# Kernel tuning notes

Measured on AMD Instinct MI355X. Metric: run time of the kernel, lower is better.

## Reference

```python
"""Hybrid decoder trunk: 4 interleaved layers (MLA, RWKV-7, MLA, RWKV-7), each a single SiLU-gated mixer sub-layer with a 4-head memory cross-attention head group.

Inputs:  x (BATCH, SEQ, D_MODEL) float32, mem (BATCH, 256, D_MODEL) float32,
         positions (BATCH, SEQ) int32 plus per-layer parameters.
Output:  (BATCH, SEQ, D_MODEL) float32, after the final RMSNorm.
"""
import jax
import jax.numpy as jnp
from jax import lax

D_MODEL = 1024
BATCH = 4
SEQ = 8192
DEPTH = 4

N_MEM = 256
X_HEADS = 4
X_HEAD_DIM = 128
X_WIDTH = X_HEADS * X_HEAD_DIM
MLA_HEADS = 12
QK_NOPE = 128
QK_ROPE = 64
V_HEAD = 128
Q_LORA = 384
KV_LORA = 256
ROPE_THETA = 10000.0
MIX_WIDTH = MLA_HEADS * V_HEAD
INNER = MIX_WIDTH + X_WIDTH
RWKV_HEAD = 64
RWKV_HEADS = MIX_WIDTH // RWKV_HEAD
DECAY_LORA = 64
ICLR_LORA = 64
GN_EPS = 64e-5
NORM_EPS = 1e-6
Q_BLOCK = 128
N_MIXERS = 2
N_MLA = (DEPTH + 1) // 2
N_RWKV = DEPTH // 2
MLA_IN = Q_LORA + KV_LORA + QK_ROPE + X_WIDTH + INNER
RWKV_SHIFT = 3 * MIX_WIDTH + DECAY_LORA + ICLR_LORA
RWKV_IN = RWKV_SHIFT + X_WIDTH + INNER


def split_cols(u, sizes):
    out, start = [], 0
    for n in sizes:
        out.append(u[..., start:start + n])
        start += n
    return out


def rmsnorm(x, g):
    xf = x.astype(jnp.float32)
    y = xf * lax.rsqrt(jnp.mean(xf * xf, axis=-1, keepdims=True) + NORM_EPS)
    return (y * g.astype(jnp.float32)).astype(x.dtype)


def rope_tables(positions):
    inv_freq = ROPE_THETA ** (-jnp.arange(0, QK_ROPE, 2, dtype=jnp.float32) / QK_ROPE)
    ang = positions.astype(jnp.float32)[..., None] * inv_freq
    return jnp.cos(ang), jnp.sin(ang)


def apply_rope(x, cos, sin):
    cos = cos.astype(x.dtype)
    sin = sin.astype(x.dtype)
    x1, x2 = x[..., 0::2], x[..., 1::2]
    return jnp.stack([x1 * cos - x2 * sin, x1 * sin + x2 * cos], axis=-1).reshape(x.shape)


def causal_block_attention(q_nope, q_rope, k_nope, k_rope, v):
    B, S, H, _ = q_nope.shape
    n_blocks = S // Q_BLOCK
    scale = (QK_NOPE + QK_ROPE) ** -0.5
    key_idx = jnp.arange(S)

    def to_blocks(t):
        return jnp.moveaxis(t.reshape(B, n_blocks, Q_BLOCK, *t.shape[2:]), 1, 0)

    def one_block(args):
        qn, qr, blk = args
        s = (jnp.einsum('bqhd,bkhd->bhqk', qn, k_nope)
             + jnp.einsum('bqhr,bkr->bhqk', qr, k_rope)).astype(jnp.float32) * scale
        q_idx = blk * Q_BLOCK + jnp.arange(Q_BLOCK)
        s = jnp.where(key_idx[None, :] <= q_idx[:, None], s, -jnp.inf)
        p = jax.nn.softmax(s, axis=-1).astype(v.dtype)
        return jnp.einsum('bhqk,bkhd->bqhd', p, v)

    out = lax.map(one_block, (to_blocks(q_nope), to_blocks(q_rope), jnp.arange(n_blocks)))
    return jnp.moveaxis(out, 0, 1).reshape(B, S, H * V_HEAD)


def mla_mixer(c_q, c_kv, k_rope_raw, cos, sin, q_norm_g, kv_norm_g, w_uq, w_ukv):
    B, S, _ = c_q.shape
    q = (rmsnorm(c_q, q_norm_g) @ w_uq).reshape(B, S, MLA_HEADS, QK_NOPE + QK_ROPE)
    q_nope = q[..., :QK_NOPE]
    q_rope = apply_rope(q[..., QK_NOPE:], cos[:, :, None, :], sin[:, :, None, :])
    kv = (rmsnorm(c_kv, kv_norm_g) @ w_ukv).reshape(B, S, MLA_HEADS, QK_NOPE + V_HEAD)
    k_nope, v = kv[..., :QK_NOPE], kv[..., QK_NOPE:]
    k_rope = apply_rope(k_rope_raw, cos, sin)
    return causal_block_attention(q_nope, q_rope, k_nope, k_rope, v)


def rwkv7_scan(r, w, k, v, kk, a):
    B, S, H, N = r.shape

    def step(state, inp):
        r_t, w_t, k_t, v_t, kk_t, a_t = inp
        sa = jnp.einsum('bhvk,bhk->bhv', state, -kk_t)
        state = (state * w_t[:, :, None, :]
                 + sa[..., None] * (kk_t * a_t)[:, :, None, :]
                 + v_t[..., None] * k_t[:, :, None, :])
        return state, jnp.einsum('bhvk,bhk->bhv', state, r_t)

    xs = tuple(jnp.moveaxis(t, 1, 0) for t in (r, w, k, v, kk, a))
    _, y = lax.scan(step, jnp.zeros((B, H, N, N), jnp.float32), xs)
    return jnp.moveaxis(y, 0, 1)


def rwkv7_mixer(u_shift, mu, w0, w2, a0, a2, k_k, k_a, r_k, gn_w, gn_b):
    B, S, _ = u_shift.shape
    f32 = jnp.float32
    u = u_shift.astype(f32)
    u_prev = jnp.pad(u[:, :-1], ((0, 0), (1, 0), (0, 0)))
    u = u + (u_prev - u) * mu.astype(f32)
    r, k, v, wd, ad = split_cols(u, (MIX_WIDTH, MIX_WIDTH, MIX_WIDTH, DECAY_LORA, ICLR_LORA))
    w = -jax.nn.softplus(-(w0.astype(f32) + jnp.tanh(wd) @ w2.astype(f32))) - 0.5
    decay = jnp.exp(-jnp.exp(w))
    a = jax.nn.sigmoid(a0.astype(f32) + ad @ a2.astype(f32))

    def heads(t):
        return t.reshape(B, S, RWKV_HEADS, RWKV_HEAD)

    kk = heads(k * k_k.astype(f32))
    kk = kk / jnp.maximum(jnp.linalg.norm(kk, axis=-1, keepdims=True), 1e-12)
    k = k * (1.0 + (a - 1.0) * k_a.astype(f32))
    r, decay, k, v, a = heads(r), heads(decay), heads(k), heads(v), heads(a)
    y = rwkv7_scan(r, decay, k, v, kk, a)
    mean = jnp.mean(y, axis=-1, keepdims=True)
    var = jnp.mean(jnp.square(y - mean), axis=-1, keepdims=True)
    y = (y - mean) * lax.rsqrt(var + GN_EPS)
    y = y * gn_w.astype(f32).reshape(RWKV_HEADS, RWKV_HEAD) + gn_b.astype(f32).reshape(RWKV_HEADS, RWKV_HEAD)
    bonus = jnp.sum(r * k * r_k.astype(f32).reshape(RWKV_HEADS, RWKV_HEAD), axis=-1, keepdims=True) * v
    return (y + bonus).reshape(B, S, MIX_WIDTH).astype(u_shift.dtype)


def memory_attention(q, mem_k, mem_v):
    B, S = q.shape[:2]
    s = jnp.einsum('bshd,bmhd->bhsm', q, mem_k).astype(jnp.float32) * X_HEAD_DIM ** -0.5
    p = jax.nn.softmax(s, axis=-1).astype(mem_v.dtype)
    return jnp.einsum('bhsm,bmhd->bshd', p, mem_v).reshape(B, S, X_WIDTH)


def setup_inputs(seed: int = 0) -> dict:
    key = jax.random.key(seed)
    ks = iter(jax.random.split(key, 32))

    def nrm(shape, scale):
        return scale * jax.random.normal(next(ks), shape, jnp.float32)

    def gain(shape):
        return 1.0 + nrm(shape, 0.02)

    def unif(shape, lo, hi):
        return jax.random.uniform(next(ks), shape, jnp.float32, lo, hi)

    x = nrm((BATCH, SEQ, D_MODEL), 1.0)
    mem = nrm((BATCH, N_MEM, D_MODEL), 1.0)
    offset = jax.random.randint(next(ks), (BATCH, 1), 0, 4096, dtype=jnp.int32)
    positions = (offset + jnp.arange(SEQ, dtype=jnp.int32)[None, :]).astype(jnp.int32)
    return {
        'x': x,
        'mem': mem,
        'positions': positions,
        'norm_g': gain((DEPTH, D_MODEL)),
        'mem_norm_g': gain((DEPTH, D_MODEL)),
        'w_mem_kv': nrm((DEPTH, D_MODEL, 2 * X_WIDTH), D_MODEL ** -0.5),
        'w_in_mla': nrm((N_MLA, D_MODEL, MLA_IN), D_MODEL ** -0.5),
        'mla_q_norm_g': gain((N_MLA, Q_LORA)),
        'mla_kv_norm_g': gain((N_MLA, KV_LORA)),
        'mla_w_uq': nrm((N_MLA, Q_LORA, MLA_HEADS * (QK_NOPE + QK_ROPE)), Q_LORA ** -0.5),
        'mla_w_ukv': nrm((N_MLA, KV_LORA, MLA_HEADS * (QK_NOPE + V_HEAD)), KV_LORA ** -0.5),
        'w_in_rwkv': nrm((N_RWKV, D_MODEL, RWKV_IN), D_MODEL ** -0.5),
        'rwkv_mu': unif((N_RWKV, RWKV_SHIFT), 0.0, 1.0),
        'rwkv_w0': unif((N_RWKV, MIX_WIDTH), -6.0, -1.0),
        'rwkv_w2': nrm((N_RWKV, DECAY_LORA, MIX_WIDTH), 0.1 * DECAY_LORA ** -0.5),
        'rwkv_a0': nrm((N_RWKV, MIX_WIDTH), 0.1),
        'rwkv_a2': nrm((N_RWKV, ICLR_LORA, MIX_WIDTH), 0.1 * ICLR_LORA ** -0.5),
        'rwkv_k_k': 0.85 + nrm((N_RWKV, MIX_WIDTH), 0.02),
        'rwkv_k_a': gain((N_RWKV, MIX_WIDTH)),
        'rwkv_r_k': nrm((N_RWKV, MIX_WIDTH), 0.1),
        'rwkv_gn_w': gain((N_RWKV, MIX_WIDTH)),
        'rwkv_gn_b': nrm((N_RWKV, MIX_WIDTH), 0.02),
        'w_out': nrm((DEPTH, INNER, D_MODEL), INNER ** -0.5),
        'final_g': gain((D_MODEL,)),
    }


def reference(x, mem, positions, norm_g, mem_norm_g, w_mem_kv, w_in_mla, mla_q_norm_g,
              mla_kv_norm_g, mla_w_uq, mla_w_ukv, w_in_rwkv, rwkv_mu, rwkv_w0, rwkv_w2,
              rwkv_a0, rwkv_a2, rwkv_k_k, rwkv_k_a, rwkv_r_k, rwkv_gn_w, rwkv_gn_b,
              w_out, final_g):
    B, S, _ = x.shape
    M = mem.shape[1]
    cos, sin = rope_tables(positions)
    for i in range(DEPTH):
        h = rmsnorm(x, norm_g[i])
        m = rmsnorm(mem, mem_norm_g[i])
        mem_k, mem_v = split_cols(m @ w_mem_kv[i], (X_WIDTH, X_WIDTH))
        mem_k = mem_k.reshape(B, M, X_HEADS, X_HEAD_DIM)
        mem_v = mem_v.reshape(B, M, X_HEADS, X_HEAD_DIM)
        j = i // N_MIXERS
        if i % N_MIXERS == 0:
            u = h @ w_in_mla[j]
            c_q, c_kv, k_rope_raw, q_mem, gate = split_cols(
                u, (Q_LORA, KV_LORA, QK_ROPE, X_WIDTH, INNER))
            mix = mla_mixer(c_q, c_kv, k_rope_raw, cos, sin, mla_q_norm_g[j],
                            mla_kv_norm_g[j], mla_w_uq[j], mla_w_ukv[j])
        else:
            u = h @ w_in_rwkv[j]
            u_shift, q_mem, gate = split_cols(u, (RWKV_SHIFT, X_WIDTH, INNER))
            mix = rwkv7_mixer(u_shift, rwkv_mu[j], rwkv_w0[j], rwkv_w2[j], rwkv_a0[j],
                              rwkv_a2[j], rwkv_k_k[j], rwkv_k_a[j], rwkv_r_k[j],
                              rwkv_gn_w[j], rwkv_gn_b[j])
        mem_out = memory_attention(q_mem.reshape(B, S, X_HEADS, X_HEAD_DIM), mem_k, mem_v)
        y = jnp.concatenate([mix, mem_out], axis=-1) * jax.nn.silu(gate)
        x = x + y @ w_out[i]
    return rmsnorm(x, final_g)
```

## Files before the change

### kernel.hip

```cpp
#include <hip/hip_runtime.h>
#include <hip/hip_cooperative_groups.h>
#include <cstdio>
#include <cstring>
namespace cg = cooperative_groups;

#define PROBE_MASK 0
#define EXTRA_SYNCS 0
#define HYP1 0
#define HYP2 0
#ifndef MULTI_LAUNCH
#define MULTI_LAUNCH 0
#endif

#define DI __device__ __forceinline__
typedef unsigned short u16;
typedef __attribute__((ext_vector_type(8))) short bf16x8;
typedef __attribute__((ext_vector_type(16))) float f32x16;
typedef __attribute__((ext_vector_type(2))) __bf16 bf2_t;
typedef __attribute__((ext_vector_type(2))) float f2_t;
typedef __attribute__((ext_vector_type(4))) unsigned u32x4;
typedef __attribute__((ext_vector_type(2))) unsigned u32x2;
#define MFMA32(a, b, c) __builtin_amdgcn_mfma_f32_32x32x16_bf16((a), (b), (c), 0, 0, 0)

constexpr int SEQ = 8192, TC = 16384;
constexpr int LDU_M = 3264, LDU_R = 7296;
constexpr int M_CQ = 0, M_CKV = 384, M_KR = 640, M_QM = 704, M_GATE = 1216;
constexpr int R_R = 0, R_K = 1536, R_V = 3072, R_WD = 4608, R_AD = 4672, R_QM = 4736, R_GATE = 5248;
constexpr int SHIFTW = 4736;

constexpr size_t OFF_WT_MEMKV = 0;
constexpr size_t OFF_WT_INMLA = OFF_WT_MEMKV + 4ull * 1024 * 1024 * 2;
constexpr size_t OFF_WT_UQ    = OFF_WT_INMLA + 2ull * 3328 * 1024 * 2;
constexpr size_t OFF_WT_UKV   = OFF_WT_UQ + 2ull * 2304 * 384 * 2;
constexpr size_t OFF_WT_INRW  = OFF_WT_UKV + 2ull * 3072 * 256 * 2;
constexpr size_t OFF_WT_OUT   = OFF_WT_INRW + 2ull * 7296 * 1024 * 2;
constexpr size_t OFF_MEMH     = OFF_WT_OUT + 4ull * 1024 * 2048 * 2;
constexpr size_t OFF_MEMK     = OFF_MEMH + 4ull * 1024 * 1024 * 2;
constexpr size_t OFF_MEMVT    = OFF_MEMK + 4ull * 4 * 4 * 256 * 128 * 2;
constexpr size_t OFF_COS      = OFF_MEMVT + 4ull * 4 * 4 * 256 * 128 * 2;
constexpr size_t OFF_SIN      = OFF_COS + 32768ull * 32 * 4;
constexpr size_t OFF_CNT      = OFF_SIN + 32768ull * 32 * 4;
constexpr size_t OFF_BAR      = OFF_CNT + 256;
constexpr size_t OFF_STATE    = OFF_BAR + 256;
constexpr size_t OFF_BND      = OFF_STATE + 96ull * 4096 * 4;
constexpr size_t OFF_H        = OFF_BND + 4ull * 4736 * 2 + 128;
constexpr size_t OFF_R        = OFF_H + 16384ull * 1024 * 2;
constexpr size_t OFF_U        = OFF_R;
constexpr size_t OFF_Q        = OFF_R + 16384ull * 3264 * 2;
constexpr size_t OFF_K        = OFF_Q + 2ull * 12 * 8192 * 192 * 2;
constexpr size_t OFF_VT       = OFF_K + 2ull * 12 * 8192 * 192 * 2;
constexpr size_t OFF_YR       = OFF_R + 16384ull * 7296 * 2;
constexpr size_t OFF_BV       = OFF_YR + 16384ull * 1536 * 2;
constexpr size_t OFF_ST       = OFF_BV + 16384ull * 1536 * 2;
constexpr size_t OFF_BS       = OFF_ST + 16384ull * 24 * 4 * 4;
constexpr size_t WS_NEED      = OFF_BS + 16384ull * 24 * 4;

constexpr int SMEM_BYTES = 110592;

struct Params {
  const float *x, *mem; const int* pos;
  const float *norm_g, *mem_norm_g, *w_mem_kv, *w_in_mla, *q_norm_g, *kv_norm_g, *w_uq, *w_ukv, *w_in_rwkv;
  const float *mu, *w0, *w2, *a0, *a2, *k_k, *k_a, *r_k, *gn_w, *gn_b, *w_out, *final_g;
  float* out; char* ws;
};

DI int otid() { int t = threadIdx.x; asm volatile("" : "+v"(t)); return t; }
DI float bf2f(unsigned v) { return __uint_as_float(v << 16); }
DI unsigned pack2(float a, float b) { f2_t v = {a, b}; bf2_t r = __builtin_convertvector(v, bf2_t); return __builtin_bit_cast(unsigned, r); }
DI u16 f2bf(float a) { return (u16)(pack2(a, 0.f) & 0xffffu); }
DI float ex2(float x) { return __builtin_amdgcn_exp2f(x); }
DI float fexp(float x) { return __builtin_amdgcn_exp2f(x * 1.4426950408889634f); }
DI float frcp(float x) { return __builtin_amdgcn_rcpf(x); }
DI float silu(float g) { return g * frcp(1.f + fexp(-g)); }
DI float wave_sum(float v) { for (int o = 32; o > 0; o >>= 1) v += __shfl_xor(v, o); return v; }
DI int crow(int reg, int h) { return (reg & 3) + 8 * (reg >> 2) + 4 * h; }
DI float dppf(float x, const int ctrl_sel) {
  int xi;
  if (ctrl_sel == 0) xi = __builtin_amdgcn_update_dpp(0, __float_as_int(x), 0xB1, 0xf, 0xf, true);
  else if (ctrl_sel == 1) xi = __builtin_amdgcn_update_dpp(0, __float_as_int(x), 0x4E, 0xf, 0xf, true);
  else xi = __builtin_amdgcn_update_dpp(0, __float_as_int(x), 0x141, 0xf, 0xf, true);
  return __int_as_float(xi);
}
DI float red4(float x) { x += dppf(x, 0); x += dppf(x, 1); return x; }
DI float red8(float x) { x += dppf(x, 0); x += dppf(x, 1); x += dppf(x, 2); return x; }
DI int gtok(bool rw, int c, int lr) { return rw ? ((lr >> 12) * 8192 + c * 4096 + (lr & 4095)) : (c * 16384 + lr); }
DI void unpack8(const uint4& v, float* f) {
  f[0] = bf2f(v.x & 0xffffu); f[1] = bf2f(v.x >> 16); f[2] = bf2f(v.y & 0xffffu); f[3] = bf2f(v.y >> 16);
  f[4] = bf2f(v.z & 0xffffu); f[5] = bf2f(v.z >> 16); f[6] = bf2f(v.w & 0xffffu); f[7] = bf2f(v.w >> 16);
}
DI uint4 pack8(const float* f) { uint4 v; v.x = pack2(f[0], f[1]); v.y = pack2(f[2], f[3]); v.z = pack2(f[4], f[5]); v.w = pack2(f[6], f[7]); return v; }

DI void transpose_tile(const float* __restrict__ src, u16* __restrict__ dst, int K, int N, int tk, int tn, int drow, float* tile) {
  const int tid = otid();
  __syncthreads();
#pragma unroll
  for (int i = 0; i < 4; ++i) {
    int kr = (tid >> 4) + 16 * i, nc = (tid & 15) * 4;
    float4 v = *(const float4*)(src + (size_t)(tk * 64 + kr) * N + tn * 64 + nc);
    tile[kr * 65 + nc] = v.x; tile[kr * 65 + nc + 1] = v.y; tile[kr * 65 + nc + 2] = v.z; tile[kr * 65 + nc + 3] = v.w;
  }
  __syncthreads();
#pragma unroll
  for (int i = 0; i < 2; ++i) {
    int n = (tid >> 3) + 32 * i, kc = (tid & 7) * 8;
    float f[8];
#pragma unroll
    for (int e = 0; e < 8; ++e) f[e] = tile[(kc + e) * 65 + n];
    *(uint4*)(dst + (size_t)(drow + n) * K + tk * 64 + kc) = pack8(f);
  }
}

DI void rms_row_bf16(const float* __restrict__ src, const float* __restrict__ g, u16* __restrict__ dst, int lane) {
  float4 v[4]; float ss = 0.f;
#pragma unroll
  for (int i = 0; i < 4; ++i) { v[i] = *(const float4*)(src + i * 256 + lane * 4); ss += v[i].x * v[i].x + v[i].y * v[i].y + v[i].z * v[i].z + v[i].w * v[i].w; }
  ss = wave_sum(ss);
  float rs = rsqrtf(ss * (1.f / 1024.f) + 1e-6f);
#pragma unroll
  for (int i = 0; i < 4; ++i) {
    float4 gg = *(const float4*)(g + i * 256 + lane * 4);
    uint2 o; o.x = pack2(v[i].x * rs * gg.x, v[i].y * rs * gg.y); o.y = pack2(v[i].z * rs * gg.z, v[i].w * rs * gg.w);
    *(uint2*)(dst + i * 256 + lane * 4) = o;
  }
}

DI void phase_prep(const Params& p, char* smem) {
  const int tid = otid(), G = gridDim.x, bid = blockIdx.x;
  char* ws = p.ws;
  if (bid == 0 && tid < 64) ((int*)(ws + OFF_CNT))[tid] = 0;
  float* tile = (float*)smem;
  for (int g0 = bid; g0 < 9168; g0 += G) {
    int g = g0;
    const float* src = nullptr; u16* dst = nullptr; int K = 0, N = 0; size_t dstr = 0; bool ukv = false;
    if (g < 1024) { src = p.w_mem_kv; dst = (u16*)(ws + OFF_WT_MEMKV); K = 1024; N = 1024; dstr = 1024ull * 1024; }
    else if ((g -= 1024) < 1632) { src = p.w_in_mla; dst = (u16*)(ws + OFF_WT_INMLA); K = 1024; N = 3264; dstr = 3328ull * 1024; }
    else if ((g -= 1632) < 432) { src = p.w_uq; dst = (u16*)(ws + OFF_WT_UQ); K = 384; N = 2304; dstr = 2304ull * 384; }
    else if ((g -= 432) < 384) { src = p.w_ukv; dst = (u16*)(ws + OFF_WT_UKV); K = 256; N = 3072; dstr = 3072ull * 256; ukv = true; }
    else if ((g -= 384) < 3648) { src = p.w_in_rwkv; dst = (u16*)(ws + OFF_WT_INRW); K = 1024; N = 7296; dstr = 7296ull * 1024; }
    else { g -= 3648; src = p.w_out; dst = (u16*)(ws + OFF_WT_OUT); K = 2048; N = 1024; dstr = 1024ull * 2048; }
    int ntn = N >> 6, per = (K >> 6) * ntn;
    int m = g / per, t = g - m * per;
    int tk = t / ntn, tn = t - tk * ntn;
    int drow = tn * 64;
    if (ukv) { const int hd = drow >> 8, dd = drow & 255; drow = (dd < 128) ? (hd * 128 + dd) : (1536 + hd * 128 + dd - 128); }
    transpose_tile(src + (size_t)m * K * N, dst + (size_t)m * dstr, K, N, tk, tn, drow, tile);
  }
  for (int i = bid * 256 + tid; i < 2 * 64 * 1024 / 8; i += G * 256) {
    int m = i / (64 * 1024 / 8), r = i - m * (64 * 1024 / 8);
    uint4 z; z.x = z.y = z.z = z.w = 0u;
    *(uint4*)((u16*)(ws + OFF_WT_INMLA) + (size_t)m * 3328 * 1024 + 3264ull * 1024 + (size_t)r * 8) = z;
  }
  float* cs = (float*)(ws + OFF_COS); float* sn = (float*)(ws + OFF_SIN);
  for (int i = bid * 256 + tid; i < 32768 * 32; i += G * 256) {
    int tk = i >> 5, pi = i & 31;
    float inv_freq = (float)exp2(-(double)(2 * pi) / 64.0 * 13.287712379549449);
    float ang = (float)p.pos[tk] * inv_freq;
    double rev = (double)ang * 0.15915494309189535;
    float fr = (float)(rev - rint(rev));
    cs[i] = __builtin_amdgcn_cosf(fr); sn[i] = __builtin_amdgcn_sinf(fr);
  }
  const int w = tid >> 6, lane = tid & 63;
  for (int row = bid * 4 + w; row < 4096; row += G * 4) {
    int L = row >> 10, m = row & 1023;
    rms_row_bf16(p.mem + (size_t)m * 1024, p.mem_norm_g + L * 1024, (u16*)(ws + OFF_MEMH) + (size_t)row * 1024, lane);
  }
}

DI void phase_norm(const Params& p, int L, int c) {
  const int tid = otid(), w = tid >> 6, lane = tid & 63;
  const bool rw = L & 1;
  const float* xs = (L == 0) ? p.x : p.out;
  u16* H = (u16*)(p.ws + OFF_H);
  for (int lr = blockIdx.x * 4 + w; lr < TC; lr += gridDim.x * 4) {
    int gt = gtok(rw, c, lr);
    rms_row_bf16(xs + (size_t)gt * 1024, p.norm_g + L * 1024, H + (size_t)lr * 1024, lane);
  }
}

DI void phase_final_norm(const Params& p) {
  const int tid = otid(), w = tid >> 6, lane = tid & 63;
  for (int row = blockIdx.x * 4 + w; row < 32768; row += gridDim.x * 4) {
    float* xr = p.out + (size_t)row * 1024;
    float4 v[4]; float ss = 0.f;
#pragma unroll
    for (int i = 0; i < 4; ++i) { v[i] = *(const float4*)(xr + i * 256 + lane * 4); ss += v[i].x * v[i].x + v[i].y * v[i].y + v[i].z * v[i].z + v[i].w * v[i].w; }
    ss = wave_sum(ss);
    float rs = rsqrtf(ss * (1.f / 1024.f) + 1e-6f);
#pragma unroll
    for (int i = 0; i < 4; ++i) {
      float4 gg = *(const float4*)(p.final_g + i * 256 + lane * 4);
      float4 o; o.x = v[i].x * rs * gg.x; o.y = v[i].y * rs * gg.y; o.z = v[i].z * rs * gg.z; o.w = v[i].w * rs * gg.w;
      *(float4*)(xr + i * 256 + lane * 4) = o;
    }
  }
}

template <int TJ, bool SWAP, class Epi>
DI void gemm_phase(const u16* __restrict__ A, size_t strideAz, int lda, const u16* __restrict__ Bt, size_t strideBz, int ldb,
                   int Z, int Mt, int Nt, int GM, int K, char* smem, const Epi& epi) {
  constexpr int BN = 64 * TJ;
  constexpr int NB = BN / 32;
  const int tid = otid(), w = tid >> 6, lane = tid & 63, r = lane & 31, h = lane >> 5;
  const int wm = w >> 1, wn = w & 1;
  u16* As = (u16*)smem;
  u16* Bs = As + 2 * 256 * 72;
  const int G = gridDim.x, per = Mt * Nt, total = Z * per;
  const int lrow = tid >> 3, lcc = (tid & 7) * 8;
  const int nk = K >> 6;
  for (int base = 0; base < total; base += G) {
    const int t = blockIdx.x;
    const int q = base + (((G & 7) == 0) ? ((t & 7) * (G >> 3) + (t >> 3)) : t);
    if (q >= total) continue;
    const int z = q / per, qq = q - z * per;
    const int grp = qq / (GM * Nt), within = qq - grp * GM * Nt;
    const int mt = grp * GM + (within % GM), nt = within / GM;
    const int mta = (HYP1 && epi.dry) ? 0 : mt, nta = (HYP1 && epi.dry) ? 0 : nt;
    const u16* Ag = A + z * strideAz + (size_t)(mta * 256 + lrow) * lda + lcc;
    const u16* Bg = Bt + z * strideBz + (size_t)(nta * BN + lrow) * ldb + lcc;
    u32x4 ra[8], rb[NB];
    f32x16 acc[4][TJ];
#pragma unroll
    for (int i = 0; i < 4; ++i)
#pragma unroll
      for (int j = 0; j < TJ; ++j)
#pragma unroll
        for (int e = 0; e < 16; ++e) acc[i][j][e] = 0.f;
    __syncthreads();
#pragma unroll
    for (int i = 0; i < 8; ++i) ra[i] = *(const u32x4*)(Ag + (size_t)(32 * i) * lda);
#pragma unroll
    for (int i = 0; i < NB; ++i) rb[i] = *(const u32x4*)(Bg + (size_t)(32 * i) * ldb);
#pragma unroll
    for (int i = 0; i < 8; ++i) *(u32x4*)(As + (lrow + 32 * i) * 72 + lcc) = ra[i];
#pragma unroll
    for (int i = 0; i < NB; ++i) *(u32x4*)(Bs + (lrow + 32 * i) * 72 + lcc) = rb[i];
#pragma unroll
    for (int i = 0; i < 8; ++i) ra[i] = *(const u32x4*)(Ag + (size_t)(32 * i) * lda + 64);
#pragma unroll
    for (int i = 0; i < NB; ++i) rb[i] = *(const u32x4*)(Bg + (size_t)(32 * i) * ldb + 64);
    __syncthreads();
    for (int kt2 = 0; kt2 < nk; kt2 += 2) {
#pragma unroll
      for (int u = 0; u < 2; ++u) {
        const int kt = kt2 + u;
        const u16* as = As + u * 256 * 72 + (128 * wm + r) * 72 + 8 * h;
        const u16* bs = Bs + u * BN * 72 + (32 * TJ * wn + r) * 72 + 8 * h;
        bf16x8 af[2][4], bfr[2][TJ];
#pragma unroll
        for (int i = 0; i < 4; ++i) af[0][i] = *(const bf16x8*)(as + (32 * i) * 72);
#pragma unroll
        for (int j = 0; j < TJ; ++j) bfr[0][j] = *(const bf16x8*)(bs + (32 * j) * 72);
#pragma unroll
        for (int ks = 0; ks < 4; ++ks) {
          if (ks < 3) {
#pragma unroll
            for (int i = 0; i < 4; ++i) af[(ks + 1) & 1][i] = *(const bf16x8*)(as + (32 * i) * 72 + 16 * (ks + 1));
#pragma unroll
            for (int j = 0; j < TJ; ++j) bfr[(ks + 1) & 1][j] = *(const bf16x8*)(bs + (32 * j) * 72 + 16 * (ks + 1));
          }
          __builtin_amdgcn_sched_barrier(0);
#pragma unroll
          for (int i = 0; i < 4; ++i)
#pragma unroll
            for (int j = 0; j < TJ; ++j)
              acc[i][j] = SWAP ? MFMA32(bfr[ks & 1][j], af[ks & 1][i], acc[i][j]) : MFMA32(af[ks & 1][i], bfr[ks & 1][j], acc[i][j]);
          if (ks == 0 && !(HYP2 && epi.dry)) {
            if (kt + 1 < nk) {
              u16* ad = As + (u ^ 1) * 256 * 72; u16* bd = Bs + (u ^ 1) * BN * 72;
#pragma unroll
              for (int i = 0; i < 8; ++i) *(u32x4*)(ad + (lrow + 32 * i) * 72 + lcc) = ra[i];
#pragma unroll
              for (int i = 0; i < NB; ++i) *(u32x4*)(bd + (lrow + 32 * i) * 72 + lcc) = rb[i];
            }
            if (kt + 2 < nk) {
#pragma unroll
              for (int i = 0; i < 8; ++i) ra[i] = *(const u32x4*)(Ag + (size_t)(32 * i) * lda + (kt + 2) * 64);
#pragma unroll
              for (int i = 0; i < NB; ++i) rb[i] = *(const u32x4*)(Bg + (size_t)(32 * i) * ldb + (kt + 2) * 64);
            }
          }
          __builtin_amdgcn_sched_barrier(0);
        }
        __syncthreads();
      }
    }
#pragma unroll
    for (int i = 0; i < 4; ++i)
#pragma unroll
      for (int j = 0; j < TJ; ++j) {
        if (SWAP) epi(z, mt * 256 + 128 * wm + 32 * i + r, nt * BN + 32 * TJ * wn + 32 * j, h, acc[i][j]);
        else epi(z, mt * 256 + 128 * wm + 32 * i, nt * BN + 32 * TJ * wn + 32 * j + r, h, acc[i][j]);
      }
  }
}

struct EpiStoreBf16 {
  u16* C; int ldc; int ncols; bool dry;
  DI void operator()(int z, int row, int colbase, int h, const f32x16& a) const {
    if (dry) return;
#pragma unroll
    for (int g = 0; g < 4; ++g) {
      const int col = colbase + 8 * g + 4 * h;
      if (col < ncols) {
        u32x2 pk = {pack2(a[4 * g], a[4 * g + 1]), pack2(a[4 * g + 2], a[4 * g + 3])};
        *(u32x2*)(C + (size_t)row * ldc + col) = pk;
      }
    }
  }
};
struct EpiResid {
  const float* xin; float* xout; bool rw; int c; bool dry;
  DI void operator()(int z, int row, int colbase, int h, const f32x16& a) const {
    if (dry) return;
    const size_t o = (size_t)gtok(rw, c, row) * 1024 + colbase + 4 * h;
#pragma unroll
    for (int g = 0; g < 4; ++g) {
      float4 v = *(const float4*)(xin + o + 8 * g);
      v.x += a[4 * g]; v.y += a[4 * g + 1]; v.z += a[4 * g + 2]; v.w += a[4 * g + 3];
      *(float4*)(xout + o + 8 * g) = v;
    }
  }
};
struct EpiUQ {
  u16* Q; const float* cs; const float* sn; int c; bool dry;
  DI void operator()(int z, int row, int colbase, int h, const f32x16& a) const {
    if (dry) return;
    const int head = colbase / 192, db = colbase - head * 192;
    const int lb = row >> 13, s = row & 8191;
    u16* qp = Q + ((size_t)(lb * 12 + head) * 8192 + s) * 192 + db + 4 * h;
    const size_t ti = (size_t)(c * 16384 + row) * 32;
#pragma unroll
    for (int g = 0; g < 4; ++g) {
      float v0 = a[4 * g], v1 = a[4 * g + 1], v2 = a[4 * g + 2], v3 = a[4 * g + 3];
      if (db >= 128) {
        const int pi = (db - 128 + 8 * g + 4 * h) >> 1;
        const float2 cc = *(const float2*)(cs + ti + pi), ss = *(const float2*)(sn + ti + pi);
        const float o0 = v0 * cc.x - v1 * ss.x, o1 = v0 * ss.x + v1 * cc.x;
        const float o2 = v2 * cc.y - v3 * ss.y, o3 = v2 * ss.y + v3 * cc.y;
        v0 = o0; v1 = o1; v2 = o2; v3 = o3;
      }
      u32x2 pk = {pack2(v0, v1), pack2(v2, v3)};
      *(u32x2*)(qp + 8 * g) = pk;
    }
  }
};
struct EpiUK {
  u16* Kb; bool dry;
  DI void operator()(int z, int row, int colbase, int h, const f32x16& a) const {
    if (dry) return;
    const int head = colbase >> 7, db = colbase & 127;
    const int lb = row >> 13, s = row & 8191;
    u16* kp = Kb + ((size_t)(lb * 12 + head) * 8192 + s) * 192 + db + 4 * h;
#pragma unroll
    for (int g = 0; g < 4; ++g) {
      u32x2 pk = {pack2(a[4 * g], a[4 * g + 1]), pack2(a[4 * g + 2], a[4 * g + 3])};
      *(u32x2*)(kp + 8 * g) = pk;
    }
  }
};
struct EpiUV {
  u16* Vt; bool dry;
  DI void operator()(int z, int rowbase, int col, int h, const f32x16& a) const {
    if (dry) return;
    const int head = col >> 7, d = col & 127;
#pragma unroll
    for (int g = 0; g < 4; ++g) {
      int lr = rowbase + 8 * g + 4 * h; int lb = lr >> 13, s = lr & 8191;
      u32x2 pk = {pack2(a[4 * g], a[4 * g + 1]), pack2(a[4 * g + 2], a[4 * g + 3])};
      *(u32x2*)(Vt + ((size_t)(lb * 12 + head) * 128 + d) * 8192 + s) = pk;
    }
  }
};
struct EpiMemKV {
  u16* MK; u16* MVt; bool dry;
  DI void operator()(int z, int rowbase, int col, int h, const f32x16& a) const {
    if (col < 512) {
      const int xh = col >> 7, d = col & 127;
#pragma unroll
      for (int e = 0; e < 16; ++e) {
        int m = rowbase + crow(e, h); int b = m >> 8, mi = m & 255;
        MK[((size_t)((z * 4 + b) * 4 + xh) * 256 + mi) * 128 + d] = f2bf(a[e]);
      }
    } else {
      const int n = col - 512, xh = n >> 7, d = n & 127;
#pragma unroll
      for (int g = 0; g < 4; ++g) {
        int m = rowbase + 8 * g + 4 * h; int b = m >> 8, mi = m & 255;
        uint2 pk; pk.x = pack2(a[4 * g], a[4 * g + 1]); pk.y = pack2(a[4 * g + 2], a[4 * g + 3]);
        *(uint2*)(MVt + ((size_t)((z * 4 + b) * 4 + xh) * 128 + d) * 256 + mi) = pk;
      }
    }
  }
};

DI void phase_kvprep(const Params& p, int L, int c) {
  const int tid = otid(), w = tid >> 6, lane = tid & 63;
  const int j = L >> 1;
  u16* U = (u16*)(p.ws + OFF_U); u16* Kb = (u16*)(p.ws + OFF_K);
  const float* cs = (const float*)(p.ws + OFF_COS); const float* sn = (const float*)(p.ws + OFF_SIN);
  for (int lr = blockIdx.x * 4 + w; lr < TC; lr += gridDim.x * 4) {
    u16* row = U + (size_t)lr * LDU_M;
    float fq[8], fk[8]; float sq = 0.f, sk = 0.f;
    if (lane < 48) { uint4 v = *(const uint4*)(row + M_CQ + lane * 8); unpack8(v, fq);
#pragma unroll
      for (int e = 0; e < 8; ++e) sq += fq[e] * fq[e]; }
    if (lane < 32) { uint4 v = *(const uint4*)(row + M_CKV + lane * 8); unpack8(v, fk);
#pragma unroll
      for (int e = 0; e < 8; ++e) sk += fk[e] * fk[e]; }
    sq = wave_sum(sq); sk = wave_sum(sk);
    float rq = rsqrtf(sq * (1.f / 384.f) + 1e-6f), rk = rsqrtf(sk * (1.f / 256.f) + 1e-6f);
    if (lane < 48) {
      const float* g = p.q_norm_g + j * 384 + lane * 8;
#pragma unroll
      for (int e = 0; e < 8; ++e) fq[e] = fq[e] * rq * g[e];
      *(uint4*)(row + M_CQ + lane * 8) = pack8(fq);
    }
    if (lane < 32) {
      const float* g = p.kv_norm_g + j * 256 + lane * 8;
#pragma unroll
      for (int e = 0; e < 8; ++e) fk[e] = fk[e] * rk * g[e];
      *(uint4*)(row + M_CKV + lane * 8) = pack8(fk);
    }
    if (lane < 8) {
      float f[8], o[8]; uint4 v = *(const uint4*)(row + M_KR + lane * 8); unpack8(v, f);
      int gt = c * 16384 + lr;
#pragma unroll
      for (int i = 0; i < 4; ++i) {
        float cc = cs[gt * 32 + lane * 4 + i], ss = sn[gt * 32 + lane * 4 + i];
        o[2 * i] = f[2 * i] * cc - f[2 * i + 1] * ss; o[2 * i + 1] = f[2 * i] * ss + f[2 * i + 1] * cc;
      }
      uint4 pk = pack8(o);
      int lb = lr >> 13, s = lr & 8191;
#pragma unroll
      for (int hd = 0; hd < 12; ++hd) *(uint4*)(Kb + ((size_t)(lb * 12 + hd) * 8192 + s) * 192 + 128 + lane * 8) = pk;
    }
  }
}

template <int DQK>
DI void attn_item(const u16* __restrict__ Qp, int ldq, const u16* __restrict__ Kp, const u16* __restrict__ Vtp, int ldv,
                  int nkt, int q0, bool causal, float c, u16* Yp, int ldy, char* smem, bool dry) {
  constexpr int KLD = DQK + 8;
  constexpr int NKC = DQK * 64 / 8 / 256;
  constexpr int NKS = DQK / 16;
  constexpr int CPR = DQK / 8;
  u16* Ks = (u16*)smem;
  u16* Vs = Ks + 64 * KLD;
  const int tid = otid(), w = tid >> 6, lane = tid & 63, r = lane & 31, h = lane >> 5;
  bf16x8 qf[NKS];
  {
    const u16* qrow = Qp + (size_t)(32 * w + r) * ldq + 8 * h;
#pragma unroll
    for (int ks = 0; ks < NKS; ++ks) qf[ks] = *(const bf16x8*)(qrow + 16 * ks);
  }
  f32x16 o[4];
#pragma unroll
  for (int dt = 0; dt < 4; ++dt)
#pragma unroll
    for (int e = 0; e < 16; ++e) o[dt][e] = 0.f;
  float m = -INFINITY, l = 0.f;
  u32x4 kst[NKC], vst[4];
  const int vd = tid >> 3, vc8 = tid & 7;
  {
#pragma unroll
    for (int i = 0; i < NKC; ++i) kst[i] = *(const u32x4*)(Kp + (size_t)(tid + 256 * i) * 8);
#pragma unroll
    for (int i = 0; i < 4; ++i) vst[i] = *(const u32x4*)(Vtp + (size_t)(vd + 32 * i) * ldv + vc8 * 8);
  }
  const int qmin = q0 + 32 * w;
  for (int kt = 0; kt < nkt; ++kt) {
    __syncthreads();
#pragma unroll
    for (int i = 0; i < NKC; ++i) { int id = tid + 256 * i; int row = id / CPR, cc = id - row * CPR; *(u32x4*)(Ks + row * KLD + cc * 8) = kst[i]; }
#pragma unroll
    for (int i = 0; i < 4; ++i) {
      u16* dst = Vs + (vd + 32 * i) * 72 + 16 * (vc8 >> 1) + 4 * (vc8 & 1);
      u32x2 lo = {vst[i].x, vst[i].y}, hi = {vst[i].z, vst[i].w};
      *(u32x2*)dst = lo; *(u32x2*)(dst + 8) = hi;
    }
    __syncthreads();
    if (kt + 1 < nkt) {
      const u16* kg = Kp + (size_t)(kt + 1) * 64 * DQK;
#pragma unroll
      for (int i = 0; i < NKC; ++i) kst[i] = *(const u32x4*)(kg + (size_t)(tid + 256 * i) * 8);
#pragma unroll
      for (int i = 0; i < 4; ++i) vst[i] = *(const u32x4*)(Vtp + (size_t)(vd + 32 * i) * ldv + (kt + 1) * 64 + vc8 * 8);
    }
    if (causal && kt * 64 > qmin + 31) continue;
    f32x16 s0, s1;
#pragma unroll
    for (int e = 0; e < 16; ++e) { s0[e] = 0.f; s1[e] = 0.f; }
    {
      const u16* k0 = Ks + r * KLD + 8 * h;
#pragma unroll
      for (int ks = 0; ks < NKS; ++ks) {
        bf16x8 a0 = *(const bf16x8*)(k0 + 16 * ks), a1 = *(const bf16x8*)(k0 + 32 * KLD + 16 * ks);
        s0 = MFMA32(a0, qf[ks], s0); s1 = MFMA32(a1, qf[ks], s1);
      }
    }
    if (causal && kt * 64 + 63 > qmin) {
      const int qi = qmin + r;
#pragma unroll
      for (int e = 0; e < 16; ++e) {
        int key = kt * 64 + crow(e, h);
        if (key > qi) s0[e] = -INFINITY;
        if (key + 32 > qi) s1[e] = -INFINITY;
      }
    }
    float mx = fmaxf(s0[0], s1[0]);
#pragma unroll
    for (int e = 1; e < 16; ++e) mx = fmaxf(mx, fmaxf(s0[e], s1[e]));
    mx = fmaxf(mx, __shfl_xor(mx, 32));
    if (__builtin_amdgcn_ballot_w64((mx - m) * c > 8.f) != 0ull) {
      const float mn = fmaxf(m, mx);
      const float alpha = ex2((m - mn) * c);
      m = mn;
      l *= alpha;
#pragma unroll
      for (int dt = 0; dt < 4; ++dt)
#pragma unroll
        for (int e = 0; e < 16; ++e) o[dt][e] *= alpha;
    }
    const float mc = m * c;
    float ps = 0.f;
#pragma unroll
    for (int e = 0; e < 16; ++e) { s0[e] = ex2(fmaf(s0[e], c, -mc)); s1[e] = ex2(fmaf(s1[e], c, -mc)); ps += s0[e] + s1[e]; }
    l += ps;
    bf16x8 pf[4];
    {
      u32x4 t;
      t.x = pack2(s0[0], s0[1]); t.y = pack2(s0[2], s0[3]); t.z = pack2(s0[4], s0[5]); t.w = pack2(s0[6], s0[7]); pf[0] = __builtin_bit_cast(bf16x8, t);
      t.x = pack2(s0[8], s0[9]); t.y = pack2(s0[10], s0[11]); t.z = pack2(s0[12], s0[13]); t.w = pack2(s0[14], s0[15]); pf[1] = __builtin_bit_cast(bf16x8, t);
      t.x = pack2(s1[0], s1[1]); t.y = pack2(s1[2], s1[3]); t.z = pack2(s1[4], s1[5]); t.w = pack2(s1[6], s1[7]); pf[2] = __builtin_bit_cast(bf16x8, t);
      t.x = pack2(s1[8], s1[9]); t.y = pack2(s1[10], s1[11]); t.z = pack2(s1[12], s1[13]); t.w = pack2(s1[14], s1[15]); pf[3] = __builtin_bit_cast(bf16x8, t);
    }
    {
      const u16* v0 = Vs + r * 72 + 8 * h;
#pragma unroll
      for (int kk = 0; kk < 4; ++kk)
#pragma unroll
        for (int dt = 0; dt < 4; ++dt) {
          bf16x8 a = *(const bf16x8*)(v0 + (32 * dt) * 72 + 16 * kk);
          o[dt] = MFMA32(a, pf[kk], o[dt]);
        }
    }
  }
  const float lt = l + __shfl_xor(l, 32);
  const float inv = 1.f / lt;
  if (dry) return;
  u16* yrow = Yp + (size_t)(32 * w + r) * ldy;
#pragma unroll
  for (int dt = 0; dt < 4; ++dt)
#pragma unroll
    for (int g = 0; g < 4; ++g) {
      const int d = 32 * dt + 8 * g + 4 * h;
      uint2 gv = *(const uint2*)(yrow + d);
      float g0 = bf2f(gv.x & 0xffffu), g1 = bf2f(gv.x >> 16), g2 = bf2f(gv.y & 0xffffu), g3 = bf2f(gv.y >> 16);
      uint2 ov;
      ov.x = pack2(o[dt][4 * g] * inv * silu(g0), o[dt][4 * g + 1] * inv * silu(g1));
      ov.y = pack2(o[dt][4 * g + 2] * inv * silu(g2), o[dt][4 * g + 3] * inv * silu(g3));
      *(uint2*)(yrow + d) = ov;
    }
}

DI void memattn_item(const Params& p, int L, int c, int item, char* smem, bool dry) {
  const bool rw = L & 1;
  const int ldu = rw ? LDU_R : LDU_M, oq = rw ? R_QM : M_QM, og = rw ? R_GATE : M_GATE;
  const int tile = item >> 2, xh = item & 3;
  const int b = gtok(rw, c, tile * 128) >> 13;
  u16* U = (u16*)(p.ws + OFF_U);
  const u16* MK = (const u16*)(p.ws + OFF_MEMK) + (size_t)((L * 4 + b) * 4 + xh) * 256 * 128;
  const u16* MV = (const u16*)(p.ws + OFF_MEMVT) + (size_t)((L * 4 + b) * 4 + xh) * 128 * 256;
  attn_item<128>(U + (size_t)tile * 128 * ldu + oq + xh * 128, ldu, MK, MV, 256, 4, 0, false,
                 0.08838834764831845f * 1.4426950408889634f, U + (size_t)tile * 128 * ldu + og + 1536 + xh * 128, ldu, smem, dry);
}

DI void phase_attn(const Params& p, int L, int c, char* smem, int* s_item, bool dry) {
  int* cnt = (int*)(p.ws + OFF_CNT) + (L * 2 + c) + (dry ? 8 : 0);
  u16* U = (u16*)(p.ws + OFF_U);
  const u16* Q = (const u16*)(p.ws + OFF_Q); const u16* Kb = (const u16*)(p.ws + OFF_K); const u16* Vt = (const u16*)(p.ws + OFF_VT);
  for (;;) {
    __syncthreads();
    if (otid() == 0) *s_item = atomicAdd(cnt, 1);
    __syncthreads();
    const int item = *s_item;
    if (item >= 1536 + 512) break;
    if (item < 1536) {
      const int qt = 63 - item / 24, bh = item % 24;
      const int lb = bh / 12, head = bh - lb * 12;
      const int q0 = qt * 128;
      attn_item<192>(Q + ((size_t)(lb * 12 + head) * 8192 + q0) * 192, 192, Kb + (size_t)(lb * 12 + head) * 8192 * 192,
                     Vt + (size_t)(lb * 12 + head) * 128 * 8192, 8192, 2 * (qt + 1), q0, true,
                     0.07216878364870323f * 1.4426950408889634f,
                     U + (size_t)(lb * 8192 + q0) * LDU_M + M_GATE + head * 128, LDU_M, smem, dry);
    } else {
      memattn_item(p, L, c, item - 1536, smem, dry);
    }
  }
}

DI void scan_item(const Params& p, int L, int c, int item, char* smem, bool dry) {
  const int tid = otid(), w = tid >> 6, lane = tid & 63, r = lane & 31, h = lane >> 5;
  const int j = L >> 1;
  const int b = item / 48, rem = item - b * 48, head = rem >> 1, half = rem & 1;
  float* PA  = (float*)smem;
  float* LO  = PA;
  float* Vst = PA + 32 * 5 * 64;
  float* Yst = Vst + 32 * 32;
  float* PRM = Yst + 32 * 32;
  float* BON = PRM + 10 * 64;
  u16* A1  = (u16*)(BON + 32);
  u16* W2t = A1 + 2 * 32 * 72;
  const u16* U = (const u16*)(p.ws + OFF_U);
  const u16* BND = (const u16*)(p.ws + OFF_BND);
  u16* YR = (u16*)(p.ws + OFF_YR); u16* BV = (u16*)(p.ws + OFF_BV);
  float* ST = (float*)(p.ws + OFF_ST); float* BS = (float*)(p.ws + OFF_BS);
  float* STATE = (float*)(p.ws + OFF_STATE);
  __syncthreads();
  if (tid < 64) {
    const float* mu = p.mu + j * SHIFTW;
    const int hc = head * 64 + tid;
    PRM[0 * 64 + tid] = mu[R_R + hc]; PRM[1 * 64 + tid] = mu[R_K + hc]; PRM[2 * 64 + tid] = mu[R_WD + tid]; PRM[3 * 64 + tid] = mu[R_AD + tid];
    PRM[4 * 64 + tid] = p.w0[j * 1536 + hc]; PRM[5 * 64 + tid] = p.a0[j * 1536 + hc]; PRM[6 * 64 + tid] = p.k_k[j * 1536 + hc];
    PRM[7 * 64 + tid] = p.k_a[j * 1536 + hc]; PRM[8 * 64 + tid] = p.r_k[j * 1536 + hc];
    PRM[9 * 64 + tid] = (tid < 32) ? mu[R_V + head * 64 + 32 * half + tid] : 0.f;
  }
  for (int e = tid; e < 8192; e += 256) {
    int arr = e >> 12, jj = (e >> 6) & 63, cc = e & 63;
    const float* src = (arr ? p.a2 : p.w2) + (size_t)j * 64 * 1536;
    W2t[(arr * 64 + cc) * 72 + jj] = f2bf(src[jj * 1536 + head * 64 + cc]);
  }
  const int rowl = lane >> 3, ks = lane & 7, row32 = 8 * w + rowl;
  float S[8];
  {
    float* sp = STATE + ((size_t)((b * 24 + head) * 64 + 32 * half + row32)) * 64 + 8 * ks;
#pragma unroll
    for (int i = 0; i < 8; ++i) S[i] = (c == 0) ? 0.f : sp[i];
  }
  const int tt = tid >> 3, cs = tid & 7;
  uint4 Rr_c, Rr_p, Rk_c, Rk_p, Rw_c, Rw_p, Ra_c, Ra_p, Rv_c, Rv_p;
  const uint4 zero4 = {0u, 0u, 0u, 0u};
  auto load_raw = [&](int tc) {
    const int lr = b * 4096 + tc * 32 + tt;
    const int s = c * 4096 + tc * 32 + tt;
    const u16* cur = U + (size_t)lr * LDU_R;
    const u16* prv = (s == 4096 && c == 1) ? (BND + (size_t)b * SHIFTW) : (cur - LDU_R);
    const bool hp = (s != 0);
    Rr_c = *(const uint4*)(cur + R_R + head * 64 + cs * 8);  Rr_p = hp ? *(const uint4*)(prv + R_R + head * 64 + cs * 8) : zero4;
    Rk_c = *(const uint4*)(cur + R_K + head * 64 + cs * 8);  Rk_p = hp ? *(const uint4*)(prv + R_K + head * 64 + cs * 8) : zero4;
    Rw_c = *(const uint4*)(cur + R_WD + cs * 8);             Rw_p = hp ? *(const uint4*)(prv + R_WD + cs * 8) : zero4;
    Ra_c = *(const uint4*)(cur + R_AD + cs * 8);             Ra_p = hp ? *(const uint4*)(prv + R_AD + cs * 8) : zero4;
    const int vo = R_V + head * 64 + 32 * half + (cs & 3) * 8;
    Rv_c = *(const uint4*)(cur + vo);                        Rv_p = hp ? *(const uint4*)(prv + vo) : zero4;
  };
  load_raw(0);
  __syncthreads();
  for (int tc = 0; tc < 128; ++tc) {
    const int lr = b * 4096 + tc * 32 + tt;
    float rm[8], km[8];
    {
      float cu[8], pv[8], t8[8];
      unpack8(Rr_c, cu); unpack8(Rr_p, pv);
#pragma unroll
      for (int e = 0; e < 8; ++e) rm[e] = cu[e] + (pv[e] - cu[e]) * PRM[0 * 64 + cs * 8 + e];
      unpack8(Rk_c, cu); unpack8(Rk_p, pv);
#pragma unroll
      for (int e = 0; e < 8; ++e) km[e] = cu[e] + (pv[e] - cu[e]) * PRM[1 * 64 + cs * 8 + e];
      unpack8(Rw_c, cu); unpack8(Rw_p, pv);
#pragma unroll
      for (int e = 0; e < 8; ++e) {
        float xw = cu[e] + (pv[e] - cu[e]) * PRM[2 * 64 + cs * 8 + e];
        float ee = ex2(xw * 2.8853900817779268f);
        t8[e] = 1.f - 2.f * frcp(ee + 1.f);
      }
      *(uint4*)(A1 + (0 * 32 + tt) * 72 + cs * 8) = pack8(t8);
      unpack8(Ra_c, cu); unpack8(Ra_p, pv);
#pragma unroll
      for (int e = 0; e < 8; ++e) t8[e] = cu[e] + (pv[e] - cu[e]) * PRM[3 * 64 + cs * 8 + e];
      *(uint4*)(A1 + (1 * 32 + tt) * 72 + cs * 8) = pack8(t8);
      unpack8(Rv_c, cu); unpack8(Rv_p, pv);
      if (cs < 4) {
#pragma unroll
        for (int e = 0; e < 8; ++e) Vst[tt * 32 + cs * 8 + e] = cu[e] + (pv[e] - cu[e]) * PRM[9 * 64 + cs * 8 + e];
      }
    }
    __syncthreads();
    {
      const int arr = w >> 1, nt = w & 1;
      f32x16 acc;
#pragma unroll
      for (int e = 0; e < 16; ++e) acc[e] = 0.f;
#pragma unroll
      for (int k4 = 0; k4 < 4; ++k4) {
        bf16x8 a = *(const bf16x8*)(A1 + (arr * 32 + r) * 72 + 16 * k4 + 8 * h);
        bf16x8 bw = *(const bf16x8*)(W2t + (arr * 64 + 32 * nt + r) * 72 + 16 * k4 + 8 * h);
        acc = MFMA32(a, bw, acc);
      }
#pragma unroll
      for (int e = 0; e < 16; ++e) LO[(arr * 32 + crow(e, h)) * 64 + 32 * nt + r] = acc[e];
    }
    __syncthreads();
    float lw[8], la[8];
    {
      float4 t0 = *(const float4*)(LO + (0 * 32 + tt) * 64 + cs * 8), t1 = *(const float4*)(LO + (0 * 32 + tt) * 64 + cs * 8 + 4);
      lw[0] = t0.x; lw[1] = t0.y; lw[2] = t0.z; lw[3] = t0.w; lw[4] = t1.x; lw[5] = t1.y; lw[6] = t1.z; lw[7] = t1.w;
      t0 = *(const float4*)(LO + (1 * 32 + tt) * 64 + cs * 8); t1 = *(const float4*)(LO + (1 * 32 + tt) * 64 + cs * 8 + 4);
      la[0] = t0.x; la[1] = t0.y; la[2] = t0.z; la[3] = t0.w; la[4] = t1.x; la[5] = t1.y; la[6] = t1.z; la[7] = t1.w;
    }
    __syncthreads();
    {
      float dec[8], kk[8], av[8], kp[8];
      float ssq = 0.f, bon = 0.f;
#pragma unroll
      for (int e = 0; e < 8; ++e) {
        const int ch = cs * 8 + e;
        float xx = -(lw[e] + PRM[4 * 64 + ch]);
        float sp = fmaxf(xx, 0.f) + __logf(1.f + fexp(-fabsf(xx)));
        float wv = -sp - 0.5f;
        dec[e] = fexp(-fexp(wv));
        float a = frcp(1.f + fexp(-(la[e] + PRM[5 * 64 + ch])));
        av[e] = a;
        kk[e] = km[e] * PRM[6 * 64 + ch];
        ssq += kk[e] * kk[e];
        kp[e] = km[e] * (1.f + (a - 1.f) * PRM[7 * 64 + ch]);
        bon += rm[e] * kp[e] * PRM[8 * 64 + ch];
      }
      ssq = red8(ssq); bon = red8(bon);
      const float inv = 1.f / fmaxf(sqrtf(ssq), 1e-12f);
      float nk[8], bb[8];
#pragma unroll
      for (int e = 0; e < 8; ++e) { float kn = kk[e] * inv; nk[e] = -kn; bb[e] = kn * av[e]; }
      float* pa = PA + tt * 320 + cs * 8;
      *(float4*)(pa) = make_float4(dec[0], dec[1], dec[2], dec[3]); *(float4*)(pa + 4) = make_float4(dec[4], dec[5], dec[6], dec[7]);
      *(float4*)(pa + 64) = make_float4(nk[0], nk[1], nk[2], nk[3]); *(float4*)(pa + 68) = make_float4(nk[4], nk[5], nk[6], nk[7]);
      *(float4*)(pa + 128) = make_float4(bb[0], bb[1], bb[2], bb[3]); *(float4*)(pa + 132) = make_float4(bb[4], bb[5], bb[6], bb[7]);
      *(float4*)(pa + 192) = make_float4(kp[0], kp[1], kp[2], kp[3]); *(float4*)(pa + 196) = make_float4(kp[4], kp[5], kp[6], kp[7]);
      *(float4*)(pa + 256) = make_float4(rm[0], rm[1], rm[2], rm[3]); *(float4*)(pa + 260) = make_float4(rm[4], rm[5], rm[6], rm[7]);
      if (cs == 0) BON[tt] = bon;
    }
    __syncthreads();
    if (tc + 1 < 128) load_raw(tc + 1);
    {
      const float* pa0 = PA + ks * 8;
      const float* vs0 = Vst + row32;
      float4 d0 = *(const float4*)(pa0), d1 = *(const float4*)(pa0 + 4);
      float4 n0 = *(const float4*)(pa0 + 64), n1 = *(const float4*)(pa0 + 68);
      float4 b0 = *(const float4*)(pa0 + 128), b1 = *(const float4*)(pa0 + 132);
      float4 k0 = *(const float4*)(pa0 + 192), k1 = *(const float4*)(pa0 + 196);
      float4 r0 = *(const float4*)(pa0 + 256), r1 = *(const float4*)(pa0 + 260);
      float vv = vs0[0];
#pragma unroll 2
      for (int t = 0; t < 32; ++t) {
        const float* pa = pa0 + (t + 1) * 320;
        const float4 xd0 = *(const float4*)(pa), xd1 = *(const float4*)(pa + 4);
        const float4 xn0 = *(const float4*)(pa + 64), xn1 = *(const float4*)(pa + 68);
        const float4 xb0 = *(const float4*)(pa + 128), xb1 = *(const float4*)(pa + 132);
        const float4 xk0 = *(const float4*)(pa + 192), xk1 = *(const float4*)(pa + 196);
        const float4 xr0 = *(const float4*)(pa + 256), xr1 = *(const float4*)(pa + 260);
        const float xvv = vs0[(t + 1) * 32];
        __builtin_amdgcn_sched_barrier(0);
        float sa0 = S[0] * n0.x, sa1 = S[1] * n0.y;
        sa0 = fmaf(S[2], n0.z, sa0); sa1 = fmaf(S[3], n0.w, sa1);
        sa0 = fmaf(S[4], n1.x, sa0); sa1 = fmaf(S[5], n1.y, sa1);
        sa0 = fmaf(S[6], n1.z, sa0); sa1 = fmaf(S[7], n1.w, sa1);
        float sa = red8(sa0 + sa1);
        S[0] = fmaf(sa, b0.x, fmaf(S[0], d0.x, vv * k0.x)); S[1] = fmaf(sa, b0.y, fmaf(S[1], d0.y, vv * k0.y));
        S[2] = fmaf(sa, b0.z, fmaf(S[2], d0.z, vv * k0.z)); S[3] = fmaf(sa, b0.w, fmaf(S[3], d0.w, vv * k0.w));
        S[4] = fmaf(sa, b1.x, fmaf(S[4], d1.x, vv * k1.x)); S[5] = fmaf(sa, b1.y, fmaf(S[5], d1.y, vv * k1.y));
        S[6] = fmaf(sa, b1.z, fmaf(S[6], d1.z, vv * k1.z)); S[7] = fmaf(sa, b1.w, fmaf(S[7], d1.w, vv * k1.w));
        float y0 = S[0] * r0.x, y1 = S[1] * r0.y;
        y0 = fmaf(S[2], r0.z, y0); y1 = fmaf(S[3], r0.w, y1);
        y0 = fmaf(S[4], r1.x, y0); y1 = fmaf(S[5], r1.y, y1);
        y0 = fmaf(S[6], r1.z, y0); y1 = fmaf(S[7], r1.w, y1);
        float y = red8(y0 + y1);
        if (ks == 0) Yst[t * 32 + row32] = y;
        __builtin_amdgcn_sched_barrier(0);
        d0 = xd0; d1 = xd1; n0 = xn0; n1 = xn1; b0 = xb0; b1 = xb1; k0 = xk0; k1 = xk1; r0 = xr0; r1 = xr1; vv = xvv;
      }
    }
    __syncthreads();
    {
      const int c4 = cs & 3;
      float y8[8], v8[8];
      float4 t0 = *(const float4*)(Yst + tt * 32 + c4 * 8), t1 = *(const float4*)(Yst + tt * 32 + c4 * 8 + 4);
      y8[0] = t0.x; y8[1] = t0.y; y8[2] = t0.z; y8[3] = t0.w; y8[4] = t1.x; y8[5] = t1.y; y8[6] = t1.z; y8[7] = t1.w;
      float sm = 0.f, sq = 0.f;
#pragma unroll
      for (int e = 0; e < 8; ++e) { sm += y8[e]; sq += y8[e] * y8[e]; }
      sm = red4(sm); sq = red4(sq);
      const float bon = BON[tt];
      t0 = *(const float4*)(Vst + tt * 32 + c4 * 8); t1 = *(const float4*)(Vst + tt * 32 + c4 * 8 + 4);
      v8[0] = t0.x * bon; v8[1] = t0.y * bon; v8[2] = t0.z * bon; v8[3] = t0.w * bon; v8[4] = t1.x * bon; v8[5] = t1.y * bon; v8[6] = t1.z * bon; v8[7] = t1.w * bon;
      if (cs < 4 && !dry) {
        const size_t o = (size_t)lr * 1536 + head * 64 + 32 * half + cs * 8;
        *(uint4*)(YR + o) = pack8(y8);
        *(uint4*)(BV + o) = pack8(v8);
        if (cs == 0) {
          float* stp = ST + ((size_t)(lr * 24 + head) * 2 + half) * 2;
          stp[0] = sm; stp[1] = sq;
        }
      }
    }
  }
  if (c == 0 && !dry) {
    float* sp = STATE + ((size_t)((b * 24 + head) * 64 + 32 * half + row32)) * 64 + 8 * ks;
#pragma unroll
    for (int i = 0; i < 8; ++i) sp[i] = S[i];
  }
}

DI void phase_scan(const Params& p, int L, int c, char* smem, int* s_item, bool dry) {
  for (int item = blockIdx.x; item < 192; item += gridDim.x) scan_item(p, L, c, item, smem, dry);
  int* cnt = (int*)(p.ws + OFF_CNT) + (L * 2 + c) + (dry ? 8 : 0);
  for (;;) {
    __syncthreads();
    if (otid() == 0) *s_item = atomicAdd(cnt, 1);
    __syncthreads();
    const int item = *s_item;
    if (item >= 512) break;
    memattn_item(p, L, c, item, smem, dry);
  }
}

DI void phase_finalize(const Params& p, int L, int c) {
  const int j = L >> 1;
  u16* U = (u16*)(p.ws + OFF_U);
  const u16* YR = (const u16*)(p.ws + OFF_YR); const u16* BV = (const u16*)(p.ws + OFF_BV);
  const float* ST = (const float*)(p.ws + OFF_ST);
  const int G = gridDim.x;
  for (int idx = blockIdx.x * 256 + otid(); idx < TC * 192; idx += G * 256) {
    const int lr = idx / 192, c8 = idx - lr * 192, ch0 = c8 * 8, head = ch0 >> 6;
    const float4 st = *(const float4*)(ST + (size_t)(lr * 24 + head) * 4);
    const float mean = (st.x + st.z) * (1.f / 64.f);
    const float var = (st.y + st.w) * (1.f / 64.f) - mean * mean;
    const float rstd = rsqrtf(fmaxf(var, 0.f) + 64e-5f);
    float y[8], bv[8], g[8], o[8];
    unpack8(*(const uint4*)(YR + (size_t)lr * 1536 + ch0), y);
    unpack8(*(const uint4*)(BV + (size_t)lr * 1536 + ch0), bv);
    u16* gp = U + (size_t)lr * LDU_R + R_GATE + ch0;
    unpack8(*(const uint4*)gp, g);
    const float* gw = p.gn_w + j * 1536 + ch0; const float* gb = p.gn_b + j * 1536 + ch0;
#pragma unroll
    for (int e = 0; e < 8; ++e) o[e] = ((y[e] - mean) * rstd * gw[e] + gb[e] + bv[e]) * silu(g[e]);
    *(uint4*)gp = pack8(o);
  }
  if (c == 0) {
    u16* BND = (u16*)(p.ws + OFF_BND);
    for (int idx = blockIdx.x * 256 + otid(); idx < 4 * (SHIFTW / 8); idx += G * 256) {
      const int b = idx / (SHIFTW / 8), cc = idx - b * (SHIFTW / 8);
      *(uint4*)(BND + (size_t)b * SHIFTW + cc * 8) = *(const uint4*)(U + (size_t)(b * 4096 + 4095) * LDU_R + cc * 8);
    }
  }
}

enum { PH_PREP = 0, PH_NORM, PH_GEMM_IN, PH_KVPREP, PH_GEMM_UP, PH_ATTN, PH_SCAN, PH_FINALIZE, PH_GEMM_OUT, PH_FINAL };
constexpr int NSTEPS = 46;

DI void decode_step(int step, int& ph, int& L, int& c) {
  if (step == 0) { ph = PH_PREP; L = 0; c = 0; return; }
  if (step == NSTEPS - 1) { ph = PH_FINAL; L = 0; c = 0; return; }
  int s = step - 1;
  int pr = s / 22, rem = s - pr * 22;
  if (rem < 12) {
    L = 2 * pr; c = rem / 6; int k = rem - c * 6;
    ph = (k == 0) ? PH_NORM : (k == 1) ? PH_GEMM_IN : (k == 2) ? PH_KVPREP : (k == 3) ? PH_GEMM_UP : (k == 4) ? PH_ATTN : PH_GEMM_OUT;
  } else {
    rem -= 12; L = 2 * pr + 1; c = rem / 5; int k = rem - c * 5;
    ph = (k == 0) ? PH_NORM : (k == 1) ? PH_GEMM_IN : (k == 2) ? PH_SCAN : (k == 3) ? PH_FINALIZE : PH_GEMM_OUT;
  }
}

DI void run_step(const Params& p, int ph, int L, int c, char* smem, int* s_item, bool dry) {
  char* ws = p.ws;
  const bool rw = L & 1;
  const int j = L >> 1;
  switch (ph) {
    case PH_PREP: phase_prep(p, smem); break;
    case PH_NORM:
      phase_norm(p, L, c);
      if (L == 0 && c == 0) {
        EpiMemKV epi{(u16*)(ws + OFF_MEMK), (u16*)(ws + OFF_MEMVT), false};
        gemm_phase<2, false>((const u16*)(ws + OFF_MEMH), 1024ull * 1024, 1024, (const u16*)(ws + OFF_WT_MEMKV), 1024ull * 1024, 1024, 4, 4, 8, 4, 1024, smem, epi);
      }
      break;
    case PH_GEMM_IN:
      if (!rw) {
        EpiStoreBf16 epi{(u16*)(ws + OFF_U), LDU_M, LDU_M, dry};
        gemm_phase<2, true>((const u16*)(ws + OFF_H), 0, 1024, (const u16*)(ws + OFF_WT_INMLA) + (size_t)j * 3328 * 1024, 0, 1024, 1, 64, 26, 8, 1024, smem, epi);
      } else {
        EpiStoreBf16 epi{(u16*)(ws + OFF_U), LDU_R, LDU_R, dry};
        gemm_phase<2, true>((const u16*)(ws + OFF_H), 0, 1024, (const u16*)(ws + OFF_WT_INRW) + (size_t)j * 7296 * 1024, 0, 1024, 1, 64, 57, 8, 1024, smem, epi);
      }
      break;
    case PH_KVPREP: phase_kvprep(p, L, c); break;
    case PH_GEMM_UP: {
      EpiUQ e1{(u16*)(ws + OFF_Q), (const float*)(ws + OFF_COS), (const float*)(ws + OFF_SIN), c, dry};
      gemm_phase<2, true>((const u16*)(ws + OFF_U) + M_CQ, 0, LDU_M, (const u16*)(ws + OFF_WT_UQ) + (size_t)j * 2304 * 384, 0, 384, 1, 64, 18, 8, 384, smem, e1);
      EpiUK e2{(u16*)(ws + OFF_K), dry};
      gemm_phase<2, true>((const u16*)(ws + OFF_U) + M_CKV, 0, LDU_M, (const u16*)(ws + OFF_WT_UKV) + (size_t)j * 3072 * 256, 0, 256, 1, 64, 12, 8, 256, smem, e2);
      EpiUV e3{(u16*)(ws + OFF_VT), dry};
      gemm_phase<2, false>((const u16*)(ws + OFF_U) + M_CKV, 0, LDU_M, (const u16*)(ws + OFF_WT_UKV) + (size_t)j * 3072 * 256 + 1536ull * 256, 0, 256, 1, 64, 12, 8, 256, smem, e3);
    } break;
    case PH_ATTN: phase_attn(p, L, c, smem, s_item, dry); break;
    case PH_SCAN: phase_scan(p, L, c, smem, s_item, dry); break;
    case PH_FINALIZE: phase_finalize(p, L, c); break;
    case PH_GEMM_OUT: {
      EpiResid epi{(L == 0) ? p.x : (const float*)p.out, p.out, rw, c, dry};
      gemm_phase<2, true>((const u16*)(ws + OFF_U) + (rw ? R_GATE : M_GATE), 0, rw ? LDU_R : LDU_M, (const u16*)(ws + OFF_WT_OUT) + (size_t)L * 1024 * 2048, 0, 2048,
                 1, 64, 8, 8, 2048, smem, epi);
    } break;
    case PH_FINAL: phase_final_norm(p); break;
  }
}

DI void grid_barrier(unsigned* bar, unsigned& epoch) {
  __syncthreads();
  ++epoch;
  if (threadIdx.x == 0) {
    __builtin_amdgcn_fence(__ATOMIC_RELEASE, "agent");
    asm volatile("s_waitcnt vmcnt(0)" ::: "memory");
    const unsigned target = epoch * gridDim.x;
    __hip_atomic_fetch_add(bar, 1u, __ATOMIC_RELAXED, __HIP_MEMORY_SCOPE_AGENT);
    unsigned spins = 0;
    while (__hip_atomic_load(bar, __ATOMIC_RELAXED, __HIP_MEMORY_SCOPE_AGENT) < target) {
      __builtin_amdgcn_s_sleep(2);
      if (++spins > (1u << 22)) break;
    }
    __builtin_amdgcn_fence(__ATOMIC_ACQUIRE, "agent");
    asm volatile("s_waitcnt vmcnt(0)" ::: "memory");
  }
  __syncthreads();
}

__global__ void __launch_bounds__(256, 1) hybrid_megakernel(Params p, int s_lo, int s_hi, int coop, int probe_mask) {
  __shared__ __attribute__((aligned(16))) char smem[SMEM_BYTES];
  __shared__ int s_item;
  unsigned* bar = (unsigned*)(p.ws + OFF_BAR);
  unsigned epoch = 0;
  if (coop == 2) cg::this_grid().sync();
  for (int st = s_lo; st < s_hi; ++st) {
    int ph, L, c;
    decode_step(st, ph, L, c);
    for (int rep = ((probe_mask >> ph) & 1) ? 0 : 1; rep < 2; ++rep) {
      run_step(p, ph, L, c, smem, &s_item, rep == 0);
      if (coop && (rep == 0 || st + 1 < s_hi)) grid_barrier(bar, epoch);
      if (coop) for (int xs = 0; xs < EXTRA_SYNCS; ++xs) grid_barrier(bar, epoch);
    }
  }
}

extern "C" void kernel_launch(void* const* d_in, const int* in_sizes, int n_in, void* d_out, int out_size, void* d_ws, size_t ws_size,
                              hipStream_t stream) {
  if (ws_size < WS_NEED) { fprintf(stderr, "workspace too small: %zu < %zu\n", ws_size, (size_t)WS_NEED); return; }
  Params p;
  memset(&p, 0, sizeof(p));
  p.x = (const float*)d_in[0]; p.mem = (const float*)d_in[1]; p.pos = (const int*)d_in[2];
  p.norm_g = (const float*)d_in[3]; p.mem_norm_g = (const float*)d_in[4]; p.w_mem_kv = (const float*)d_in[5];
  p.w_in_mla = (const float*)d_in[6]; p.q_norm_g = (const float*)d_in[7]; p.kv_norm_g = (const float*)d_in[8];
  p.w_uq = (const float*)d_in[9]; p.w_ukv = (const float*)d_in[10]; p.w_in_rwkv = (const float*)d_in[11];
  p.mu = (const float*)d_in[12]; p.w0 = (const float*)d_in[13]; p.w2 = (const float*)d_in[14]; p.a0 = (const float*)d_in[15];
  p.a2 = (const float*)d_in[16]; p.k_k = (const float*)d_in[17]; p.k_a = (const float*)d_in[18]; p.r_k = (const float*)d_in[19];
  p.gn_w = (const float*)d_in[20]; p.gn_b = (const float*)d_in[21]; p.w_out = (const float*)d_in[22]; p.final_g = (const float*)d_in[23];
  p.out = (float*)d_out; p.ws = (char*)d_ws;
  static int grid_blocks = 0;
  if (!grid_blocks) {
    int dev = 0, cus = 0, per_cu = 0;
    hipGetDevice(&dev);
    hipDeviceGetAttribute(&cus, hipDeviceAttributeMultiprocessorCount, dev);
    hipOccupancyMaxActiveBlocksPerMultiprocessor(&per_cu, hybrid_megakernel, 256, 0);
    if (per_cu > 2) per_cu = 2;
    if (per_cu < 1) per_cu = 1;
    grid_blocks = cus * per_cu;
  }
#if MULTI_LAUNCH
  for (int s = 0; s < NSTEPS; ++s) hipLaunchKernelGGL(hybrid_megakernel, dim3(grid_blocks), dim3(256), 0, stream, p, s, s + 1, 0, 0);
#else
  int s_lo = 0, s_hi = NSTEPS, coop = 1, probe_mask = PROBE_MASK;
  void* args[] = {&p, &s_lo, &s_hi, &coop, &probe_mask};
  hipMemsetAsync((char*)d_ws + OFF_BAR, 0, 256, stream);
  hipError_t e = hipLaunchCooperativeKernel((void*)hybrid_megakernel, dim3(grid_blocks), dim3(256), args, 0, stream);
  if (e != hipSuccess) fprintf(stderr, "cooperative launch failed: %s (grid %d)\n", hipGetErrorString(e), grid_blocks);
#endif
}
```

Measured before the change: 13.81 ms.

## Double-buffer attention K/V tiles, tile V layout, XCC-local work queues, restructure RWKV scan

Several separate changes. The causal attention loop now double-buffers K/V tiles in LDS and prefetches two tiles ahead, and stores V transposed in 64-key tiles so the global loads are contiguous. MFMA issue is software-pipelined with sched_barriers. Attention work is split into per-XCC atomic counters so blocks take items from their own chiplet queue first, and memory attention gets its own queue. The RWKV scan inner loop uses packed float2 FMAs, DPP reductions and precomputed r-dot terms to shorten the dependency chain. Dry-run flags are also threaded into more phases, and the counter area grows. In exchange the code adds LDS use, register pressure and scheduling complexity.

```diff
diff --git a/kernel.hip b/kernel.hip
--- a/kernel.hip
+++ b/kernel.hip
@@ -8,6 +8,9 @@
 #define EXTRA_SYNCS 0
 #define HYP1 0
 #define HYP2 0
+#define HYP3 0
+#define HYP4 0
+#define HYP5 0
 #ifndef MULTI_LAUNCH
 #define MULTI_LAUNCH 0
 #endif
@@ -40,7 +43,7 @@
 constexpr size_t OFF_COS      = OFF_MEMVT + 4ull * 4 * 4 * 256 * 128 * 2;
 constexpr size_t OFF_SIN      = OFF_COS + 32768ull * 32 * 4;
 constexpr size_t OFF_CNT      = OFF_SIN + 32768ull * 32 * 4;
-constexpr size_t OFF_BAR      = OFF_CNT + 256;
+constexpr size_t OFF_BAR      = OFF_CNT + 4096;
 constexpr size_t OFF_STATE    = OFF_BAR + 256;
 constexpr size_t OFF_BND      = OFF_STATE + 96ull * 4096 * 4;
 constexpr size_t OFF_H        = OFF_BND + 4ull * 4736 * 2 + 128;
@@ -127,7 +130,7 @@
 DI void phase_prep(const Params& p, char* smem) {
   const int tid = otid(), G = gridDim.x, bid = blockIdx.x;
   char* ws = p.ws;
-  if (bid == 0 && tid < 64) ((int*)(ws + OFF_CNT))[tid] = 0;
+  if (bid == 0) for (int i = tid; i < 1024; i += 256) ((int*)(ws + OFF_CNT))[i] = 0;
   float* tile = (float*)smem;
   for (int g0 = bid; g0 < 9168; g0 += G) {
     int g = g0;
@@ -177,7 +180,7 @@
   }
 }
 
-DI void phase_final_norm(const Params& p) {
+DI void phase_final_norm(const Params& p, bool dry) {
   const int tid = otid(), w = tid >> 6, lane = tid & 63;
   for (int row = blockIdx.x * 4 + w; row < 32768; row += gridDim.x * 4) {
     float* xr = p.out + (size_t)row * 1024;
@@ -190,7 +193,7 @@
     for (int i = 0; i < 4; ++i) {
       float4 gg = *(const float4*)(p.final_g + i * 256 + lane * 4);
       float4 o; o.x = v[i].x * rs * gg.x; o.y = v[i].y * rs * gg.y; o.z = v[i].z * rs * gg.z; o.w = v[i].w * rs * gg.w;
-      *(float4*)(xr + i * 256 + lane * 4) = o;
+      if (!dry) *(float4*)(xr + i * 256 + lane * 4) = o;
     }
   }
 }
@@ -367,7 +370,7 @@
     for (int g = 0; g < 4; ++g) {
       int lr = rowbase + 8 * g + 4 * h; int lb = lr >> 13, s = lr & 8191;
       u32x2 pk = {pack2(a[4 * g], a[4 * g + 1]), pack2(a[4 * g + 2], a[4 * g + 3])};
-      *(u32x2*)(Vt + ((size_t)(lb * 12 + head) * 128 + d) * 8192 + s) = pk;
+      *(u32x2*)(Vt + (((size_t)(lb * 12 + head) * 128 + (s >> 6)) * 128 + d) * 64 + (s & 63)) = pk;
     }
   }
 };
@@ -387,13 +390,13 @@
       for (int g = 0; g < 4; ++g) {
         int m = rowbase + 8 * g + 4 * h; int b = m >> 8, mi = m & 255;
         uint2 pk; pk.x = pack2(a[4 * g], a[4 * g + 1]); pk.y = pack2(a[4 * g + 2], a[4 * g + 3]);
-        *(uint2*)(MVt + ((size_t)((z * 4 + b) * 4 + xh) * 128 + d) * 256 + mi) = pk;
+        *(uint2*)(MVt + (((size_t)((z * 4 + b) * 4 + xh) * 4 + (mi >> 6)) * 128 + d) * 64 + (mi & 63)) = pk;
       }
     }
   }
 };
 
-DI void phase_kvprep(const Params& p, int L, int c) {
+DI void phase_kvprep(const Params& p, int L, int c, bool dry) {
   const int tid = otid(), w = tid >> 6, lane = tid & 63;
   const int j = L >> 1;
   u16* U = (u16*)(p.ws + OFF_U); u16* Kb = (u16*)(p.ws + OFF_K);
@@ -409,6 +412,7 @@
       for (int e = 0; e < 8; ++e) sk += fk[e] * fk[e]; }
     sq = wave_sum(sq); sk = wave_sum(sk);
     float rq = rsqrtf(sq * (1.f / 384.f) + 1e-6f), rk = rsqrtf(sk * (1.f / 256.f) + 1e-6f);
+    if (dry) continue;
     if (lane < 48) {
       const float* g = p.q_norm_g + j * 384 + lane * 8;
 #pragma unroll
@@ -444,8 +448,8 @@
   constexpr int NKC = DQK * 64 / 8 / 256;
   constexpr int NKS = DQK / 16;
   constexpr int CPR = DQK / 8;
-  u16* Ks = (u16*)smem;
-  u16* Vs = Ks + 64 * KLD;
+  constexpr int BUFE = 64 * KLD + 128 * 72;
+  u16* L0 = (u16*)smem;
   const int tid = otid(), w = tid >> 6, lane = tid & 63, r = lane & 31, h = lane >> 5;
   bf16x8 qf[NKS];
   {
@@ -461,89 +465,130 @@
   float m = -INFINITY, l = 0.f;
   u32x4 kst[NKC], vst[4];
   const int vd = tid >> 3, vc8 = tid & 7;
-  {
-#pragma unroll
-    for (int i = 0; i < NKC; ++i) kst[i] = *(const u32x4*)(Kp + (size_t)(tid + 256 * i) * 8);
-#pragma unroll
-    for (int i = 0; i < 4; ++i) vst[i] = *(const u32x4*)(Vtp + (size_t)(vd + 32 * i) * ldv + vc8 * 8);
-  }
+  int kso[NKC];
+#pragma unroll
+  for (int i = 0; i < NKC; ++i) { int id = tid + 256 * i; int row = id / CPR, cc = id - row * CPR; kso[i] = row * KLD + cc * 8; }
+  const int vso = 64 * KLD + vd * 72 + 16 * (vc8 >> 1) + 4 * (vc8 & 1);
+  __syncthreads();
+#pragma unroll
+  for (int i = 0; i < NKC; ++i) kst[i] = *(const u32x4*)(Kp + (size_t)(tid + 256 * i) * 8);
+#pragma unroll
+  for (int i = 0; i < 4; ++i) vst[i] = *(const u32x4*)(Vtp + (size_t)(tid + 256 * i) * 8);
+#pragma unroll
+  for (int i = 0; i < NKC; ++i) *(u32x4*)(L0 + kso[i]) = kst[i];
+#pragma unroll
+  for (int i = 0; i < 4; ++i) {
+    u16* dst = L0 + vso + (32 * i) * 72;
+    u32x2 lo = {vst[i].x, vst[i].y}, hi = {vst[i].z, vst[i].w};
+    *(u32x2*)dst = lo; *(u32x2*)(dst + 8) = hi;
+  }
+  if (nkt > 1) {
+    const u16* kg = Kp + (size_t)64 * DQK;
+#pragma unroll
+    for (int i = 0; i < NKC; ++i) kst[i] = *(const u32x4*)(kg + (size_t)(tid + 256 * i) * 8);
+#pragma unroll
+    for (int i = 0; i < 4; ++i) vst[i] = *(const u32x4*)(Vtp + 8192 + (size_t)(tid + 256 * i) * 8);
+  }
+  __syncthreads();
   const int qmin = q0 + 32 * w;
   for (int kt = 0; kt < nkt; ++kt) {
-    __syncthreads();
-#pragma unroll
-    for (int i = 0; i < NKC; ++i) { int id = tid + 256 * i; int row = id / CPR, cc = id - row * CPR; *(u32x4*)(Ks + row * KLD + cc * 8) = kst[i]; }
-#pragma unroll
-    for (int i = 0; i < 4; ++i) {
-      u16* dst = Vs + (vd + 32 * i) * 72 + 16 * (vc8 >> 1) + 4 * (vc8 & 1);
-      u32x2 lo = {vst[i].x, vst[i].y}, hi = {vst[i].z, vst[i].w};
-      *(u32x2*)dst = lo; *(u32x2*)(dst + 8) = hi;
-    }
-    __syncthreads();
+    const u16* Ks = L0 + (kt & 1) * BUFE;
+    const u16* Vs = Ks + 64 * KLD;
+    u16* Ln = L0 + ((kt + 1) & 1) * BUFE;
+    const bool active = !(causal && kt * 64 > qmin + 31);
+    f32x16 s0, s1;
+#pragma unroll
+    for (int e = 0; e < 16; ++e) { s0[e] = 0.f; s1[e] = 0.f; }
+    const u16* k0 = Ks + r * KLD + 8 * h;
+    bf16x8 ka[2][2];
+    if (active) {
+      ka[0][0] = *(const bf16x8*)(k0); ka[0][1] = *(const bf16x8*)(k0 + 32 * KLD);
+      ka[1][0] = *(const bf16x8*)(k0 + 16); ka[1][1] = *(const bf16x8*)(k0 + 32 * KLD + 16);
+      __builtin_amdgcn_sched_barrier(0);
+      s0 = MFMA32(ka[0][0], qf[0], s0); s1 = MFMA32(ka[0][1], qf[0], s1);
+    }
     if (kt + 1 < nkt) {
-      const u16* kg = Kp + (size_t)(kt + 1) * 64 * DQK;
+#pragma unroll
+      for (int i = 0; i < NKC; ++i) *(u32x4*)(Ln + kso[i]) = kst[i];
+#pragma unroll
+      for (int i = 0; i < 4; ++i) {
+        u16* dst = Ln + vso + (32 * i) * 72;
+        u32x2 lo = {vst[i].x, vst[i].y}, hi = {vst[i].z, vst[i].w};
+        *(u32x2*)dst = lo; *(u32x2*)(dst + 8) = hi;
+      }
+    }
+    if (kt + 2 < nkt) {
+      const u16* kg = Kp + (size_t)(kt + 2) * 64 * DQK;
 #pragma unroll
       for (int i = 0; i < NKC; ++i) kst[i] = *(const u32x4*)(kg + (size_t)(tid + 256 * i) * 8);
 #pragma unroll
-      for (int i = 0; i < 4; ++i) vst[i] = *(const u32x4*)(Vtp + (size_t)(vd + 32 * i) * ldv + (kt + 1) * 64 + vc8 * 8);
-    }
-    if (causal && kt * 64 > qmin + 31) continue;
-    f32x16 s0, s1;
-#pragma unroll
-    for (int e = 0; e < 16; ++e) { s0[e] = 0.f; s1[e] = 0.f; }
-    {
-      const u16* k0 = Ks + r * KLD + 8 * h;
-#pragma unroll
-      for (int ks = 0; ks < NKS; ++ks) {
-        bf16x8 a0 = *(const bf16x8*)(k0 + 16 * ks), a1 = *(const bf16x8*)(k0 + 32 * KLD + 16 * ks);
-        s0 = MFMA32(a0, qf[ks], s0); s1 = MFMA32(a1, qf[ks], s1);
-      }
-    }
-    if (causal && kt * 64 + 63 > qmin) {
-      const int qi = qmin + r;
-#pragma unroll
-      for (int e = 0; e < 16; ++e) {
-        int key = kt * 64 + crow(e, h);
-        if (key > qi) s0[e] = -INFINITY;
-        if (key + 32 > qi) s1[e] = -INFINITY;
-      }
-    }
-    float mx = fmaxf(s0[0], s1[0]);
-#pragma unroll
-    for (int e = 1; e < 16; ++e) mx = fmaxf(mx, fmaxf(s0[e], s1[e]));
-    mx = fmaxf(mx, __shfl_xor(mx, 32));
-    if (__builtin_amdgcn_ballot_w64((mx - m) * c > 8.f) != 0ull) {
-      const float mn = fmaxf(m, mx);
-      const float alpha = ex2((m - mn) * c);
-      m = mn;
-      l *= alpha;
-#pragma unroll
-      for (int dt = 0; dt < 4; ++dt)
-#pragma unroll
-        for (int e = 0; e < 16; ++e) o[dt][e] *= alpha;
-    }
-    const float mc = m * c;
-    float ps = 0.f;
-#pragma unroll
-    for (int e = 0; e < 16; ++e) { s0[e] = ex2(fmaf(s0[e], c, -mc)); s1[e] = ex2(fmaf(s1[e], c, -mc)); ps += s0[e] + s1[e]; }
-    l += ps;
-    bf16x8 pf[4];
-    {
-      u32x4 t;
-      t.x = pack2(s0[0], s0[1]); t.y = pack2(s0[2], s0[3]); t.z = pack2(s0[4], s0[5]); t.w = pack2(s0[6], s0[7]); pf[0] = __builtin_bit_cast(bf16x8, t);
-      t.x = pack2(s0[8], s0[9]); t.y = pack2(s0[10], s0[11]); t.z = pack2(s0[12], s0[13]); t.w = pack2(s0[14], s0[15]); pf[1] = __builtin_bit_cast(bf16x8, t);
-      t.x = pack2(s1[0], s1[1]); t.y = pack2(s1[2], s1[3]); t.z = pack2(s1[4], s1[5]); t.w = pack2(s1[6], s1[7]); pf[2] = __builtin_bit_cast(bf16x8, t);
-      t.x = pack2(s1[8], s1[9]); t.y = pack2(s1[10], s1[11]); t.z = pack2(s1[12], s1[13]); t.w = pack2(s1[14], s1[15]); pf[3] = __builtin_bit_cast(bf16x8, t);
-    }
-    {
+      for (int i = 0; i < 4; ++i) vst[i] = *(const u32x4*)(Vtp + (size_t)(kt + 2) * 8192 + (size_t)(tid + 256 * i) * 8);
+    }
+    if (active) {
+      __builtin_amdgcn_sched_barrier(0);
+#pragma unroll
+      for (int ks = 1; ks < NKS; ++ks) {
+        if (ks + 1 < NKS) {
+          ka[(ks + 1) & 1][0] = *(const bf16x8*)(k0 + 16 * (ks + 1));
+          ka[(ks + 1) & 1][1] = *(const bf16x8*)(k0 + 32 * KLD + 16 * (ks + 1));
+        }
+        __builtin_amdgcn_sched_barrier(0);
+        s0 = MFMA32(ka[ks & 1][0], qf[ks], s0); s1 = MFMA32(ka[ks & 1][1], qf[ks], s1);
+        __builtin_amdgcn_sched_barrier(0);
+      }
       const u16* v0 = Vs + r * 72 + 8 * h;
-#pragma unroll
-      for (int kk = 0; kk < 4; ++kk)
-#pragma unroll
-        for (int dt = 0; dt < 4; ++dt) {
-          bf16x8 a = *(const bf16x8*)(v0 + (32 * dt) * 72 + 16 * kk);
-          o[dt] = MFMA32(a, pf[kk], o[dt]);
+      bf16x8 va[2][4];
+#pragma unroll
+      for (int dt = 0; dt < 4; ++dt) va[0][dt] = *(const bf16x8*)(v0 + (32 * dt) * 72);
+      if (causal && kt * 64 + 63 > qmin) {
+        const int qi = qmin + r;
+#pragma unroll
+        for (int e = 0; e < 16; ++e) {
+          int key = kt * 64 + crow(e, h);
+          if (key > qi) s0[e] = -INFINITY;
+          if (key + 32 > qi) s1[e] = -INFINITY;
         }
-    }
+      }
+      float mx = fmaxf(s0[0], s1[0]);
+#pragma unroll
+      for (int e = 1; e < 16; ++e) mx = fmaxf(mx, fmaxf(s0[e], s1[e]));
+      mx = fmaxf(mx, __shfl_xor(mx, 32));
+      if (__builtin_amdgcn_ballot_w64((mx - m) * c > 8.f) != 0ull) {
+        const float mn = fmaxf(m, mx);
+        const float alpha = ex2((m - mn) * c);
+        m = mn;
+        l *= alpha;
+#pragma unroll
+        for (int dt = 0; dt < 4; ++dt)
+#pragma unroll
+          for (int e = 0; e < 16; ++e) o[dt][e] *= alpha;
+      }
+      const float mc = m * c;
+      float ps = 0.f;
+#pragma unroll
+      for (int e = 0; e < 16; ++e) { s0[e] = ex2(fmaf(s0[e], c, -mc)); s1[e] = ex2(fmaf(s1[e], c, -mc)); ps += s0[e] + s1[e]; }
+      l += ps;
+      bf16x8 pf[4];
+      {
+        u32x4 t;
+        t.x = pack2(s0[0], s0[1]); t.y = pack2(s0[2], s0[3]); t.z = pack2(s0[4], s0[5]); t.w = pack2(s0[6], s0[7]); pf[0] = __builtin_bit_cast(bf16x8, t);
+        t.x = pack2(s0[8], s0[9]); t.y = pack2(s0[10], s0[11]); t.z = pack2(s0[12], s0[13]); t.w = pack2(s0[14], s0[15]); pf[1] = __builtin_bit_cast(bf16x8, t);
+        t.x = pack2(s1[0], s1[1]); t.y = pack2(s1[2], s1[3]); t.z = pack2(s1[4], s1[5]); t.w = pack2(s1[6], s1[7]); pf[2] = __builtin_bit_cast(bf16x8, t);
+        t.x = pack2(s1[8], s1[9]); t.y = pack2(s1[10], s1[11]); t.z = pack2(s1[12], s1[13]); t.w = pack2(s1[14], s1[15]); pf[3] = __builtin_bit_cast(bf16x8, t);
+      }
+#pragma unroll
+      for (int kk = 0; kk < 4; ++kk) {
+        if (kk < 3) {
+#pragma unroll
+          for (int dt = 0; dt < 4; ++dt) va[(kk + 1) & 1][dt] = *(const bf16x8*)(v0 + (32 * dt) * 72 + 16 * (kk + 1));
+        }
+        __builtin_amdgcn_sched_barrier(0);
+#pragma unroll
+        for (int dt = 0; dt < 4; ++dt) o[dt] = MFMA32(va[kk & 1][dt], pf[kk], o[dt]);
+        __builtin_amdgcn_sched_barrier(0);
+      }
+    }
+    __syncthreads();
   }
   const float lt = l + __shfl_xor(l, 32);
   const float inv = 1.f / lt;
@@ -576,26 +621,34 @@
 }
 
 DI void phase_attn(const Params& p, int L, int c, char* smem, int* s_item, bool dry) {
-  int* cnt = (int*)(p.ws + OFF_CNT) + (L * 2 + c) + (dry ? 8 : 0);
+  int* cnt = (int*)(p.ws + OFF_CNT) + 64 + ((L * 2 + c) * 2 + (dry ? 1 : 0)) * 16;
   u16* U = (u16*)(p.ws + OFF_U);
   const u16* Q = (const u16*)(p.ws + OFF_Q); const u16* Kb = (const u16*)(p.ws + OFF_K); const u16* Vt = (const u16*)(p.ws + OFF_VT);
-  for (;;) {
-    __syncthreads();
-    if (otid() == 0) *s_item = atomicAdd(cnt, 1);
-    __syncthreads();
-    const int item = *s_item;
-    if (item >= 1536 + 512) break;
-    if (item < 1536) {
-      const int qt = 63 - item / 24, bh = item % 24;
+  const int xcc = (int)(__builtin_amdgcn_s_getreg((3 << 11) | 20) & 7u);
+  for (int k = 0; k < 8; ++k) {
+    const int x = (xcc + k) & 7;
+    for (;;) {
+      __syncthreads();
+      if (otid() == 0) *s_item = atomicAdd(cnt + x, 1);
+      __syncthreads();
+      const int item = *s_item;
+      if (item >= 192) break;
+      const int qt = 63 - (item & 63), bh = 3 * x + (item >> 6);
       const int lb = bh / 12, head = bh - lb * 12;
       const int q0 = qt * 128;
       attn_item<192>(Q + ((size_t)(lb * 12 + head) * 8192 + q0) * 192, 192, Kb + (size_t)(lb * 12 + head) * 8192 * 192,
                      Vt + (size_t)(lb * 12 + head) * 128 * 8192, 8192, 2 * (qt + 1), q0, true,
                      0.07216878364870323f * 1.4426950408889634f,
                      U + (size_t)(lb * 8192 + q0) * LDU_M + M_GATE + head * 128, LDU_M, smem, dry);
-    } else {
-      memattn_item(p, L, c, item - 1536, smem, dry);
-    }
+    }
+  }
+  for (;;) {
+    __syncthreads();
+    if (otid() == 0) *s_item = atomicAdd(cnt + 8, 1);
+    __syncthreads();
+    const int item = *s_item;
+    if (item >= 512) break;
+    memattn_item(p, L, c, item, smem, dry);
   }
 }
 
@@ -609,7 +662,8 @@
   float* Yst = Vst + 32 * 32;
   float* PRM = Yst + 32 * 32;
   float* BON = PRM + 10 * 64;
-  u16* A1  = (u16*)(BON + 32);
+  float* CC  = BON + 32;
+  u16* A1  = (u16*)(CC + 80);
   u16* W2t = A1 + 2 * 32 * 72;
   const u16* U = (const u16*)(p.ws + OFF_U);
   const u16* BND = (const u16*)(p.ws + OFF_BND);
@@ -727,56 +781,67 @@
       }
       ssq = red8(ssq); bon = red8(bon);
       const float inv = 1.f / fmaxf(sqrtf(ssq), 1e-12f);
-      float nk[8], bb[8];
-#pragma unroll
-      for (int e = 0; e < 8; ++e) { float kn = kk[e] * inv; nk[e] = -kn; bb[e] = kn * av[e]; }
+      float nk[8], bb[8], dr[8];
+      float c1 = 0.f, c2 = 0.f;
+#pragma unroll
+      for (int e = 0; e < 8; ++e) {
+        float kn = kk[e] * inv; nk[e] = -kn; bb[e] = kn * av[e];
+        c1 = fmaf(bb[e], rm[e], c1); c2 = fmaf(kp[e], rm[e], c2); dr[e] = dec[e] * rm[e];
+      }
+      c1 = red8(c1); c2 = red8(c2);
       float* pa = PA + tt * 320 + cs * 8;
       *(float4*)(pa) = make_float4(dec[0], dec[1], dec[2], dec[3]); *(float4*)(pa + 4) = make_float4(dec[4], dec[5], dec[6], dec[7]);
       *(float4*)(pa + 64) = make_float4(nk[0], nk[1], nk[2], nk[3]); *(float4*)(pa + 68) = make_float4(nk[4], nk[5], nk[6], nk[7]);
       *(float4*)(pa + 128) = make_float4(bb[0], bb[1], bb[2], bb[3]); *(float4*)(pa + 132) = make_float4(bb[4], bb[5], bb[6], bb[7]);
       *(float4*)(pa + 192) = make_float4(kp[0], kp[1], kp[2], kp[3]); *(float4*)(pa + 196) = make_float4(kp[4], kp[5], kp[6], kp[7]);
-      *(float4*)(pa + 256) = make_float4(rm[0], rm[1], rm[2], rm[3]); *(float4*)(pa + 260) = make_float4(rm[4], rm[5], rm[6], rm[7]);
-      if (cs == 0) BON[tt] = bon;
+      *(float4*)(pa + 256) = make_float4(dr[0], dr[1], dr[2], dr[3]); *(float4*)(pa + 260) = make_float4(dr[4], dr[5], dr[6], dr[7]);
+      if (cs == 0) { BON[tt] = bon; CC[tt * 2] = c1; CC[tt * 2 + 1] = c2; }
     }
     __syncthreads();
     if (tc + 1 < 128) load_raw(tc + 1);
     {
+      typedef float f2v __attribute__((ext_vector_type(2)));
+      typedef float f4v __attribute__((ext_vector_type(4)));
       const float* pa0 = PA + ks * 8;
       const float* vs0 = Vst + row32;
-      float4 d0 = *(const float4*)(pa0), d1 = *(const float4*)(pa0 + 4);
-      float4 n0 = *(const float4*)(pa0 + 64), n1 = *(const float4*)(pa0 + 68);
-      float4 b0 = *(const float4*)(pa0 + 128), b1 = *(const float4*)(pa0 + 132);
-      float4 k0 = *(const float4*)(pa0 + 192), k1 = *(const float4*)(pa0 + 196);
-      float4 r0 = *(const float4*)(pa0 + 256), r1 = *(const float4*)(pa0 + 260);
+      f4v d0 = *(const f4v*)(pa0), d1 = *(const f4v*)(pa0 + 4);
+      f4v n0 = *(const f4v*)(pa0 + 64), n1 = *(const f4v*)(pa0 + 68);
+      f4v b0 = *(const f4v*)(pa0 + 128), b1 = *(const f4v*)(pa0 + 132);
+      f4v k0 = *(const f4v*)(pa0 + 192), k1 = *(const f4v*)(pa0 + 196);
+      f4v r0 = *(const f4v*)(pa0 + 256), r1 = *(const f4v*)(pa0 + 260);
+      f2v cc = *(const f2v*)(CC);
       float vv = vs0[0];
+      f2v S01 = {S[0], S[1]}, S23 = {S[2], S[3]}, S45 = {S[4], S[5]}, S67 = {S[6], S[7]};
 #pragma unroll 2
-      for (int t = 0; t < 32; ++t) {
+      for (int t = 0; t < ((HYP4 && dry) ? 0 : 32); ++t) {
         const float* pa = pa0 + (t + 1) * 320;
-        const float4 xd0 = *(const float4*)(pa), xd1 = *(const float4*)(pa + 4);
-        const float4 xn0 = *(const float4*)(pa + 64), xn1 = *(const float4*)(pa + 68);
-        const float4 xb0 = *(const float4*)(pa + 128), xb1 = *(const float4*)(pa + 132);
-        const float4 xk0 = *(const float4*)(pa + 192), xk1 = *(const float4*)(pa + 196);
-        const float4 xr0 = *(const float4*)(pa + 256), xr1 = *(const float4*)(pa + 260);
+        const f4v xd0 = *(const f4v*)(pa), xd1 = *(const f4v*)(pa + 4);
+        const f4v xn0 = *(const f4v*)(pa + 64), xn1 = *(const f4v*)(pa + 68);
+        const f4v xb0 = *(const f4v*)(pa + 128), xb1 = *(const f4v*)(pa + 132);
+        const f4v xk0 = *(const f4v*)(pa + 192), xk1 = *(const f4v*)(pa + 196);
+        const f4v xr0 = *(const f4v*)(pa + 256), xr1 = *(const f4v*)(pa + 260);
+        const f2v xcc = *(const f2v*)(CC + (t + 1) * 2);
         const float xvv = vs0[(t + 1) * 32];
         __builtin_amdgcn_sched_barrier(0);
-        float sa0 = S[0] * n0.x, sa1 = S[1] * n0.y;
-        sa0 = fmaf(S[2], n0.z, sa0); sa1 = fmaf(S[3], n0.w, sa1);
-        sa0 = fmaf(S[4], n1.x, sa0); sa1 = fmaf(S[5], n1.y, sa1);
-        sa0 = fmaf(S[6], n1.z, sa0); sa1 = fmaf(S[7], n1.w, sa1);
-        float sa = red8(sa0 + sa1);
-        S[0] = fmaf(sa, b0.x, fmaf(S[0], d0.x, vv * k0.x)); S[1] = fmaf(sa, b0.y, fmaf(S[1], d0.y, vv * k0.y));
-        S[2] = fmaf(sa, b0.z, fmaf(S[2], d0.z, vv * k0.z)); S[3] = fmaf(sa, b0.w, fmaf(S[3], d0.w, vv * k0.w));
-        S[4] = fmaf(sa, b1.x, fmaf(S[4], d1.x, vv * k1.x)); S[5] = fmaf(sa, b1.y, fmaf(S[5], d1.y, vv * k1.y));
-        S[6] = fmaf(sa, b1.z, fmaf(S[6], d1.z, vv * k1.z)); S[7] = fmaf(sa, b1.w, fmaf(S[7], d1.w, vv * k1.w));
-        float y0 = S[0] * r0.x, y1 = S[1] * r0.y;
-        y0 = fmaf(S[2], r0.z, y0); y1 = fmaf(S[3], r0.w, y1);
-        y0 = fmaf(S[4], r1.x, y0); y1 = fmaf(S[5], r1.y, y1);
-        y0 = fmaf(S[6], r1.z, y0); y1 = fmaf(S[7], r1.w, y1);
-        float y = red8(y0 + y1);
+        f2v sa2 = S01 * n0.xy; f2v y2 = S01 * r0.xy;
+        sa2 = __builtin_elementwise_fma(S23, n0.zw, sa2); y2 = __builtin_elementwise_fma(S23, r0.zw, y2);
+        sa2 = __builtin_elementwise_fma(S45, n1.xy, sa2); y2 = __builtin_elementwise_fma(S45, r1.xy, y2);
+        sa2 = __builtin_elementwise_fma(S67, n1.zw, sa2); y2 = __builtin_elementwise_fma(S67, r1.zw, y2);
+        float sa = sa2.x + sa2.y, yp = y2.x + y2.y;
+        sa += dppf(sa, 0); yp += dppf(yp, 0);
+        sa += dppf(sa, 1); yp += dppf(yp, 1);
+        sa += dppf(sa, 2); yp += dppf(yp, 2);
+        const f2v sav = {sa, sa}, vv2 = {vv, vv};
+        S01 = __builtin_elementwise_fma(sav, b0.xy, __builtin_elementwise_fma(S01, d0.xy, vv2 * k0.xy));
+        S23 = __builtin_elementwise_fma(sav, b0.zw, __builtin_elementwise_fma(S23, d0.zw, vv2 * k0.zw));
+        S45 = __builtin_elementwise_fma(sav, b1.xy, __builtin_elementwise_fma(S45, d1.xy, vv2 * k1.xy));
+        S67 = __builtin_elementwise_fma(sav, b1.zw, __builtin_elementwise_fma(S67, d1.zw, vv2 * k1.zw));
+        const float y = fmaf(vv, cc.y, fmaf(sa, cc.x, yp));
         if (ks == 0) Yst[t * 32 + row32] = y;
         __builtin_amdgcn_sched_barrier(0);
-        d0 = xd0; d1 = xd1; n0 = xn0; n1 = xn1; b0 = xb0; b1 = xb1; k0 = xk0; k1 = xk1; r0 = xr0; r1 = xr1; vv = xvv;
-      }
+        d0 = xd0; d1 = xd1; n0 = xn0; n1 = xn1; b0 = xb0; b1 = xb1; k0 = xk0; k1 = xk1; r0 = xr0; r1 = xr1; vv = xvv; cc = xcc;
+      }
+      S[0] = S01.x; S[1] = S01.y; S[2] = S23.x; S[3] = S23.y; S[4] = S45.x; S[5] = S45.y; S[6] = S67.x; S[7] = S67.y;
     }
     __syncthreads();
     {
@@ -811,7 +876,7 @@
 
 DI void phase_scan(const Params& p, int L, int c, char* smem, int* s_item, bool dry) {
   for (int item = blockIdx.x; item < 192; item += gridDim.x) scan_item(p, L, c, item, smem, dry);
-  int* cnt = (int*)(p.ws + OFF_CNT) + (L * 2 + c) + (dry ? 8 : 0);
+  int* cnt = (int*)(p.ws + OFF_CNT) + 64 + ((L * 2 + c) * 2 + (dry ? 1 : 0)) * 16 + 8;
   for (;;) {
     __syncthreads();
     if (otid() == 0) *s_item = atomicAdd(cnt, 1);
@@ -822,7 +887,7 @@
   }
 }
 
-DI void phase_finalize(const Params& p, int L, int c) {
+DI void phase_finalize(const Params& p, int L, int c, bool dry) {
   const int j = L >> 1;
   u16* U = (u16*)(p.ws + OFF_U);
   const u16* YR = (const u16*)(p.ws + OFF_YR); const u16* BV = (const u16*)(p.ws + OFF_BV);
@@ -842,7 +907,7 @@
     const float* gw = p.gn_w + j * 1536 + ch0; const float* gb = p.gn_b + j * 1536 + ch0;
 #pragma unroll
     for (int e = 0; e < 8; ++e) o[e] = ((y[e] - mean) * rstd * gw[e] + gb[e] + bv[e]) * silu(g[e]);
-    *(uint4*)gp = pack8(o);
+    if (!dry) *(uint4*)gp = pack8(o);
   }
   if (c == 0) {
     u16* BND = (u16*)(p.ws + OFF_BND);
@@ -870,7 +935,8 @@
   }
 }
 
-DI void run_step(const Params& p, int ph, int L, int c, char* smem, int* s_item, bool dry) {
+DI void run_step(const Params& p, int ph, int L, int c, char* smem, int* s_item, bool dry_in) {
+  const bool dry = dry_in && !(HYP5 && (ph == PH_GEMM_IN || ph == PH_GEMM_UP));
   char* ws = p.ws;
   const bool rw = L & 1;
   const int j = L >> 1;
@@ -892,7 +958,7 @@
         gemm_phase<2, true>((const u16*)(ws + OFF_H), 0, 1024, (const u16*)(ws + OFF_WT_INRW) + (size_t)j * 7296 * 1024, 0, 1024, 1, 64, 57, 8, 1024, smem, epi);
       }
       break;
-    case PH_KVPREP: phase_kvprep(p, L, c); break;
+    case PH_KVPREP: phase_kvprep(p, L, c, dry); break;
     case PH_GEMM_UP: {
       EpiUQ e1{(u16*)(ws + OFF_Q), (const float*)(ws + OFF_COS), (const float*)(ws + OFF_SIN), c, dry};
       gemm_phase<2, true>((const u16*)(ws + OFF_U) + M_CQ, 0, LDU_M, (const u16*)(ws + OFF_WT_UQ) + (size_t)j * 2304 * 384, 0, 384, 1, 64, 18, 8, 384, smem, e1);
@@ -903,13 +969,13 @@
     } break;
     case PH_ATTN: phase_attn(p, L, c, smem, s_item, dry); break;
     case PH_SCAN: phase_scan(p, L, c, smem, s_item, dry); break;
-    case PH_FINALIZE: phase_finalize(p, L, c); break;
+    case PH_FINALIZE: phase_finalize(p, L, c, dry); break;
     case PH_GEMM_OUT: {
       EpiResid epi{(L == 0) ? p.x : (const float*)p.out, p.out, rw, c, dry};
       gemm_phase<2, true>((const u16*)(ws + OFF_U) + (rw ? R_GATE : M_GATE), 0, rw ? LDU_R : LDU_M, (const u16*)(ws + OFF_WT_OUT) + (size_t)L * 1024 * 2048, 0, 2048,
                  1, 64, 8, 8, 2048, smem, epi);
     } break;
-    case PH_FINAL: phase_final_norm(p); break;
+    case PH_FINAL: phase_final_norm(p, dry); break;
   }
 }
 
```

Result: no change. 13.62 ms (-1.4%).
